# Performance work log

Hardware: AMD Instinct MI355X
Metric: run time of the kernel (lower is better)

## Reference

```python
"""Hybrid bidirectional encoder trunk: DEPTH layers shared by two request groups.

Each layer (pre-RMSNorm, plain residual adds):
  x += 1/2 * SwiGLU_1(RMSNorm(x))                       (macaron half-step FFN)
  h  = RMSNorm(x); p = h @ W_in                          (ONE combined input projection)
  three parallel token mixers on column slices of p:
    A  bidirectional Hyena (order 2): centred width-3 short conv, x1-gate, FFT long conv
       with implicit per-channel filters (forward + backward, length L), x0-gate
    B  grouped-query attention, per-head RMS q/k norm, 2-D axial rotary (row / column)
    C  differential attention with learned lambda and shared T5 relative-position bias
  each branch projected to D_MODEL, merged by per-channel sigmoid gates (from p),
  x += merged @ W_out                                    (ONE output projection)
  x += 1/2 * SwiGLU_2(RMSNorm(x))                       (macaron half-step FFN)
final RMSNorm.

Inputs : x_prompt (BATCH, SEQ, D_MODEL), x_sample (DEC_BATCH, DEC_SEQ, D_MODEL), weights.
Outputs: (y_prompt (BATCH, SEQ, D_MODEL), y_sample (DEC_BATCH, DEC_SEQ, D_MODEL)).
"""
import math
import jax, jax.numpy as jnp
from jax import lax

D_MODEL = 1024
BATCH = 4
SEQ = 8192
DEPTH = 2
DEC_BATCH = 1
DEC_SEQ = 16384

GRID_W = 64
Q_BLOCK = 128
NORM_EPS = 1e-6
D_FF = 2816
D_HY = 512
HY_IN = 3 * D_HY
SHORT_CONV = 3
POS_BANDS = 16
POS_EMB = 1 + 2 * POS_BANDS
FILT_HID = 64
DECAY_TARGET = 1e-2
FAST_DECAY_PCT = 0.3
SLOW_DECAY_PCT = 1.5
HEAD_DIM = 64
N_Q_HEADS = 8
N_KV_HEADS = 2
GQA_GROUP = N_Q_HEADS // N_KV_HEADS
D_GQA = N_Q_HEADS * HEAD_DIM
D_GQA_KV = N_KV_HEADS * HEAD_DIM
ROPE_THETA = 10000.0
N_DIFF_HEADS = 4
D_DIFF = N_DIFF_HEADS * 2 * HEAD_DIM
DIFF_SUBLN_EPS = 1e-5
N_BUCKETS = 32
MAX_DISTANCE = 128
N_BRANCHES = 3
D_BRANCH = 512
OFF_HY = 0
OFF_GQ = OFF_HY + HY_IN
OFF_GK = OFF_GQ + D_GQA
OFF_GV = OFF_GK + D_GQA_KV
OFF_DQ = OFF_GV + D_GQA_KV
OFF_DK = OFF_DQ + D_DIFF
OFF_DV = OFF_DK + D_DIFF
OFF_GATE = OFF_DV + D_DIFF
IN_COLS = OFF_GATE + N_BRANCHES * D_MODEL


F32 = jnp.float32


def rms_norm(x, g, eps=NORM_EPS):
    xf = x.astype(F32)
    y = xf * lax.rsqrt(jnp.mean(xf * xf, axis=-1, keepdims=True) + eps)
    return (y * g.astype(F32)).astype(x.dtype)


def swiglu_ffn(x, norm_g, w_in, w_out):
    h = rms_norm(x, norm_g)
    gate, up = jnp.split(h @ w_in, 2, axis=-1)
    return (jax.nn.silu(gate) * up) @ w_out


def short_conv(u, w, b):
    up = jnp.pad(u, ((0, 0), (1, 1), (0, 0)))
    return up[:, :-2] * w[0] + up[:, 1:-1] * w[1] + up[:, 2:] * w[2] + b


def hyena_kernel(L, w1, b1, w2, b2, w3, freq):
    """Implicit bidirectional filter, returned as a length-2L circular kernel (2L, D_HY)."""
    t = jnp.linspace(0.0, 1.0, L, dtype=F32)[:, None]
    band = jnp.linspace(1e-4, POS_BANDS - 1, POS_BANDS, dtype=F32)
    ang = (2.0 * math.pi / L) * jnp.arange(L, dtype=F32)[:, None] * band[None, :]
    feats = jnp.concatenate([t, jnp.cos(ang), -jnp.sin(ang)], axis=-1)
    fr = freq.astype(F32)
    h = jnp.sin(fr * (feats @ w1.astype(F32) + b1.astype(F32)))
    h = jnp.sin(fr * (h @ w2.astype(F32) + b2.astype(F32)))
    h = h @ w3.astype(F32)
    max_decay = math.log(DECAY_TARGET) / FAST_DECAY_PCT
    min_decay = math.log(DECAY_TARGET) / SLOW_DECAY_PCT
    deltas = jnp.linspace(min_decay, max_decay, D_HY, dtype=F32)
    decay = jnp.exp(-t * jnp.abs(deltas)[None, :])
    h_fwd = h[:, :D_HY] * decay
    h_bwd = h[:, D_HY:] * decay
    return jnp.concatenate([h_fwd, jnp.zeros((1, D_HY), F32), h_bwd[:0:-1]], axis=0)


def hyena_mixer(u, conv_w, conv_b, kernel, skip):
    L = u.shape[1]
    u = short_conv(u, conv_w, conv_b)
    x0, x1, v = jnp.split(u, 3, axis=-1)
    z = (v * x1).astype(F32)
    n = 2 * L
    zf = jnp.fft.rfft(z, n=n, axis=1)
    kf = jnp.fft.rfft(kernel, n=n, axis=0)
    y = jnp.fft.irfft(zf * kf[None], n=n, axis=1)[:, :L]
    y = y + z * skip.astype(F32)
    return x0 * y.astype(u.dtype)


def axial_rope_tables(L):
    rows = L // GRID_W
    row = jnp.repeat(jnp.arange(rows, dtype=F32), GRID_W)
    col = jnp.tile(jnp.arange(GRID_W, dtype=F32), rows)
    half = HEAD_DIM // 2
    inv = ROPE_THETA ** (-jnp.arange(0, half, 2, dtype=F32) / half)
    ang = jnp.concatenate([row[:, None] * inv, col[:, None] * inv], axis=-1)
    return jnp.cos(ang), jnp.sin(ang)


def apply_rope(x, cos, sin):
    shp = x.shape
    xr = x.astype(F32).reshape(shp[:-1] + (shp[-1] // 2, 2))
    c = cos[None, :, None, :]
    s = sin[None, :, None, :]
    a, b = xr[..., 0], xr[..., 1]
    out = jnp.stack([a * c - b * s, a * s + b * c], axis=-1).reshape(shp)
    return out.astype(x.dtype)


def t5_bucket(rel):
    nb = N_BUCKETS // 2
    max_exact = nb // 2
    ret = jnp.where(rel > 0, nb, 0)
    n = jnp.abs(rel)
    nf = jnp.maximum(n, 1).astype(F32)
    large = max_exact + (jnp.log(nf / max_exact) / math.log(MAX_DISTANCE / max_exact)
                         * (nb - max_exact)).astype(jnp.int32)
    large = jnp.minimum(large, nb - 1)
    return ret + jnp.where(n < max_exact, n, large)


def sweep_query_blocks(block_fn, qs):
    """Apply block_fn(start, *q_blocks) to consecutive 128-query blocks; qs are (B, L, ...)."""
    B, L = qs[0].shape[:2]
    nb = L // Q_BLOCK
    blocks = tuple(jnp.moveaxis(q.reshape((B, nb, Q_BLOCK) + q.shape[2:]), 1, 0) for q in qs)
    starts = jnp.arange(nb, dtype=jnp.int32) * Q_BLOCK
    out = lax.map(lambda a: block_fn(a[0], *a[1]), (starts, blocks))
    return jnp.moveaxis(out, 0, 1).reshape((B, L) + out.shape[3:])


def gqa_mixer(q, k, v, q_norm, k_norm, cos, sin):
    B, L = q.shape[:2]
    q = q.reshape(B, L, N_Q_HEADS, HEAD_DIM)
    k = k.reshape(B, L, N_KV_HEADS, HEAD_DIM)
    v = v.reshape(B, L, N_KV_HEADS, HEAD_DIM)
    q = apply_rope(rms_norm(q, q_norm), cos, sin) * (HEAD_DIM ** -0.5)
    k = apply_rope(rms_norm(k, k_norm), cos, sin)
    q = q.reshape(B, L, N_KV_HEADS, GQA_GROUP, HEAD_DIM)

    def block(start, qb):
        s = jnp.einsum('bqhgd,bkhd->bhgqk', qb, k).astype(F32)
        p = jax.nn.softmax(s, axis=-1).astype(v.dtype)
        return jnp.einsum('bhgqk,bkhd->bqhgd', p, v)

    o = sweep_query_blocks(block, (q,))
    return o.reshape(B, L, D_GQA)


def diff_mixer(q, k, v, lam_params, subln_g, rel_bias, lam_init):
    B, L = q.shape[:2]
    q = q.reshape(B, L, N_DIFF_HEADS, 2, HEAD_DIM) * (HEAD_DIM ** -0.5)
    k = k.reshape(B, L, N_DIFF_HEADS, 2, HEAD_DIM)
    v = v.reshape(B, L, N_DIFF_HEADS, 2 * HEAD_DIM)
    lp = lam_params.astype(F32)
    lam = jnp.exp(jnp.sum(lp[0] * lp[1])) - jnp.exp(jnp.sum(lp[2] * lp[3])) + lam_init
    kpos = jnp.arange(L, dtype=jnp.int32)
    table = rel_bias.astype(F32)

    def block(start, qb):
        qpos = start + jnp.arange(Q_BLOCK, dtype=jnp.int32)
        bucket = t5_bucket(kpos[None, :] - qpos[:, None])
        bias = jnp.moveaxis(table[bucket], -1, 0)
        s = jnp.einsum('bqhcd,bkhcd->bchqk', qb, k).astype(F32) + bias
        p = jax.nn.softmax(s, axis=-1)
        a = (p[:, 0] - lam * p[:, 1]).astype(v.dtype)
        return jnp.einsum('bhqk,bkhe->bqhe', a, v)

    o = sweep_query_blocks(block, (q,))
    o = rms_norm(o, subln_g, DIFF_SUBLN_EPS) * (1.0 - lam_init)
    return o.reshape(B, L, D_DIFF)


def encoder_trunk(x, P):
    L = x.shape[1]
    cos, sin = axial_rope_tables(L)
    for l in range(DEPTH):
        x = x + 0.5 * swiglu_ffn(x, P["ffn1_norm"][l], P["ffn1_w_in"][l], P["ffn1_w_out"][l])
        h = rms_norm(x, P["mix_norm"][l])
        p = h @ P["w_in"][l]
        kernel = hyena_kernel(L, P["hy_filt_w1"][l], P["hy_filt_b1"][l], P["hy_filt_w2"][l],
                              P["hy_filt_b2"][l], P["hy_filt_w3"][l], P["hy_filt_freq"][l])
        y_hy = hyena_mixer(p[..., OFF_HY:OFF_GQ], P["hy_conv_w"][l], P["hy_conv_b"][l],
                           kernel, P["hy_skip"][l])
        y_gqa = gqa_mixer(p[..., OFF_GQ:OFF_GK], p[..., OFF_GK:OFF_GV], p[..., OFF_GV:OFF_DQ],
                          P["gqa_q_norm"][l], P["gqa_k_norm"][l], cos, sin)
        lam_init = 0.8 - 0.6 * math.exp(-0.3 * l)
        y_diff = diff_mixer(p[..., OFF_DQ:OFF_DK], p[..., OFF_DK:OFF_DV], p[..., OFF_DV:OFF_GATE],
                            P["diff_lambda"][l], P["diff_subln"][l], P["rel_bias"], lam_init)
        gates = jax.nn.sigmoid(p[..., OFF_GATE:].astype(F32)).astype(x.dtype)
        wb = P["w_branch"][l]
        merged = (gates[..., 0:D_MODEL] * (y_hy @ wb[0])
                  + gates[..., D_MODEL:2 * D_MODEL] * (y_gqa @ wb[1])
                  + gates[..., 2 * D_MODEL:3 * D_MODEL] * (y_diff @ wb[2]))
        x = x + merged @ P["w_out"][l]
        x = x + 0.5 * swiglu_ffn(x, P["ffn2_norm"][l], P["ffn2_w_in"][l], P["ffn2_w_out"][l])
    return rms_norm(x, P["final_norm"])


def setup_inputs(seed: int = 0) -> dict:
    key = jax.random.key(seed)
    ks = jax.random.split(key, 32)

    def nrm(k, shape, scale):
        return jax.random.normal(k, shape, F32) * scale

    def gain(k, shape):
        return 1.0 + 0.02 * jax.random.normal(k, shape, F32)

    return {
        "x_prompt": nrm(ks[0], (BATCH, SEQ, D_MODEL), 1.0),
        "x_sample": nrm(ks[1], (DEC_BATCH, DEC_SEQ, D_MODEL), 1.0),
        "ffn1_norm": gain(ks[2], (DEPTH, D_MODEL)),
        "ffn1_w_in": nrm(ks[3], (DEPTH, D_MODEL, 2 * D_FF), D_MODEL ** -0.5),
        "ffn1_w_out": nrm(ks[4], (DEPTH, D_FF, D_MODEL), D_FF ** -0.5),
        "mix_norm": gain(ks[5], (DEPTH, D_MODEL)),
        "w_in": nrm(ks[6], (DEPTH, D_MODEL, IN_COLS), D_MODEL ** -0.5),
        "hy_conv_w": nrm(ks[7], (DEPTH, SHORT_CONV, HY_IN), SHORT_CONV ** -0.5),
        "hy_conv_b": nrm(ks[8], (DEPTH, HY_IN), 0.02),
        "hy_filt_w1": nrm(ks[9], (DEPTH, POS_EMB, FILT_HID), POS_EMB ** -0.5),
        "hy_filt_b1": nrm(ks[10], (DEPTH, FILT_HID), 0.02),
        "hy_filt_w2": nrm(ks[11], (DEPTH, FILT_HID, FILT_HID), FILT_HID ** -0.5),
        "hy_filt_b2": nrm(ks[12], (DEPTH, FILT_HID), 0.02),
        "hy_filt_w3": nrm(ks[13], (DEPTH, FILT_HID, 2 * D_HY), 0.05 * FILT_HID ** -0.5),
        "hy_filt_freq": gain(ks[14], (DEPTH, FILT_HID)),
        "hy_skip": nrm(ks[15], (DEPTH, D_HY), 1.0),
        "gqa_q_norm": gain(ks[16], (DEPTH, HEAD_DIM)),
        "gqa_k_norm": gain(ks[17], (DEPTH, HEAD_DIM)),
        "diff_lambda": nrm(ks[18], (DEPTH, 4, HEAD_DIM), 0.1),
        "diff_subln": gain(ks[19], (DEPTH, 2 * HEAD_DIM)),
        "rel_bias": nrm(ks[20], (N_BUCKETS, N_DIFF_HEADS), 0.5),
        "w_branch": nrm(ks[21], (DEPTH, N_BRANCHES, D_BRANCH, D_MODEL), D_BRANCH ** -0.5),
        "w_out": nrm(ks[22], (DEPTH, D_MODEL, D_MODEL), D_MODEL ** -0.5),
        "ffn2_norm": gain(ks[23], (DEPTH, D_MODEL)),
        "ffn2_w_in": nrm(ks[24], (DEPTH, D_MODEL, 2 * D_FF), D_MODEL ** -0.5),
        "ffn2_w_out": nrm(ks[25], (DEPTH, D_FF, D_MODEL), D_FF ** -0.5),
        "final_norm": gain(ks[26], (D_MODEL,)),
    }


def reference(x_prompt, x_sample, ffn1_norm, ffn1_w_in, ffn1_w_out, mix_norm, w_in,
              hy_conv_w, hy_conv_b, hy_filt_w1, hy_filt_b1, hy_filt_w2, hy_filt_b2,
              hy_filt_w3, hy_filt_freq, hy_skip, gqa_q_norm, gqa_k_norm, diff_lambda,
              diff_subln, rel_bias, w_branch, w_out, ffn2_norm, ffn2_w_in, ffn2_w_out,
              final_norm):
    params = {
        "ffn1_norm": ffn1_norm, "ffn1_w_in": ffn1_w_in, "ffn1_w_out": ffn1_w_out,
        "mix_norm": mix_norm, "w_in": w_in,
        "hy_conv_w": hy_conv_w, "hy_conv_b": hy_conv_b,
        "hy_filt_w1": hy_filt_w1, "hy_filt_b1": hy_filt_b1, "hy_filt_w2": hy_filt_w2,
        "hy_filt_b2": hy_filt_b2, "hy_filt_w3": hy_filt_w3, "hy_filt_freq": hy_filt_freq,
        "hy_skip": hy_skip, "gqa_q_norm": gqa_q_norm, "gqa_k_norm": gqa_k_norm,
        "diff_lambda": diff_lambda, "diff_subln": diff_subln, "rel_bias": rel_bias,
        "w_branch": w_branch, "w_out": w_out,
        "ffn2_norm": ffn2_norm, "ffn2_w_in": ffn2_w_in, "ffn2_w_out": ffn2_w_out,
        "final_norm": final_norm,
    }
    y_prompt = encoder_trunk(x_prompt, params)
    y_sample = encoder_trunk(x_sample, params)
    return (y_prompt, y_sample)
```

## Files before the change

### kernel.hip

```cpp
#include <hip/hip_runtime.h>
#include <hip/hip_cooperative_groups.h>
#include <stdint.h>
#include <cstdio>
namespace cg = cooperative_groups;

typedef unsigned short u16;
typedef __attribute__((ext_vector_type(8))) short bf16x8;
typedef __attribute__((ext_vector_type(16))) float f32x16;
typedef __attribute__((ext_vector_type(4))) float f32x4;
typedef __attribute__((ext_vector_type(4))) unsigned u32x4;
typedef __attribute__((ext_vector_type(2))) unsigned u32x2;
typedef __attribute__((ext_vector_type(2))) __bf16 bf2_t;
typedef __attribute__((ext_vector_type(2))) float f2_t;
#define DI __device__ __forceinline__
#define MFMA(a, b, c) __builtin_amdgcn_mfma_f32_32x32x16_bf16((a), (b), (c), 0, 0, 0)

constexpr int DM = 1024, DFF = 2816, INC = 6912, TCH = 16384, NTOK = 49152;
constexpr int OFF_GQ = 1536, OFF_GK = 2048, OFF_GV = 2176, OFF_DQ = 2304, OFF_DK = 2816, OFF_DV = 3328, OFF_GATE = 3840;
constexpr float LOG2E = 1.4426950408889634f;

constexpr size_t SZ_F1IN = (size_t)5632 * 1024 * 2, SZ_F1OUT = (size_t)1024 * 2816 * 2, SZ_WIN = (size_t)6912 * 1024 * 2,
                 SZ_WBR = (size_t)3 * 1024 * 512 * 2, SZ_WOUT = (size_t)1024 * 1024 * 2;
constexpr size_t O_F1IN = 0, O_F1OUT = O_F1IN + SZ_F1IN, O_WIN = O_F1OUT + SZ_F1OUT, O_WBR = O_WIN + SZ_WIN, O_WOUT = O_WBR + SZ_WBR,
                 O_F2IN = O_WOUT + SZ_WOUT, O_F2OUT = O_F2IN + SZ_F1IN, O_FILT8 = O_F2OUT + SZ_F1OUT,
                 O_FILT16 = O_FILT8 + (size_t)512 * 16384 * 2, O_MISC = O_FILT16 + (size_t)512 * 32768 * 2,
                 O_P = O_MISC + 65536, O_HN = O_P + (size_t)TCH * INC * 2, O_ZT = O_HN + (size_t)TCH * 1024 * 2,
                 O_YT = O_ZT + (size_t)TCH * 512 * 2, O_DIFFO = O_YT + (size_t)TCH * 512 * 2, O_VTG = O_DIFFO + (size_t)TCH * 1024 * 2,
                 O_VTD = O_VTG + (size_t)TCH * 128 * 2, O_YHY = O_VTD + (size_t)TCH * 512 * 2, O_YGQ = O_YHY + (size_t)TCH * 512 * 2,
                 O_YDF = O_YGQ + (size_t)TCH * 512 * 2, O_END = O_YDF + (size_t)TCH * 512 * 2;
static_assert(O_END <= (size_t)536870912, "workspace overflow");
constexpr int SMEM_BYTES = 61440;
#define REP_GEMM 1
#define REP_ATTN 1
#define REP_HY 1
#define REP_SMALL 1
#define REP_SYNC 1
#define GSYNC() do { for (int rs_ = 0; rs_ < REP_SYNC; ++rs_) xcd_barrier(xb); } while (0)


#define XB_TMO      128
#define XB_XCNT(j)  (256  + 64 * (j))
#define XB_XSUB(j)  (1280 + 64 * (j))
#define XB_XGEN(j)  (2304 + 64 * (j))
#define XB_TOP      3328
#define XB_TOPGEN   3392
#define XCD_BAR_WORDS 3456
#define XB_SPIN_CAP (1u << 21)
#define LAS __attribute__((address_space(3)))
DI unsigned xb_ld(unsigned* p)              { return __hip_atomic_load(p, __ATOMIC_RELAXED, __HIP_MEMORY_SCOPE_AGENT); }
DI unsigned xb_add(unsigned* p, unsigned v) { return __hip_atomic_fetch_add(p, v, __ATOMIC_RELAXED, __HIP_MEMORY_SCOPE_AGENT); }
DI unsigned xb_xcc_id() { return (unsigned)__builtin_amdgcn_s_getreg((3 << 11) | 20) & 0xFu; }
#define XB_SPIN(cond, bar) do { unsigned _sp = 0; while (cond) { __builtin_amdgcn_s_sleep(1); \
    if ((++_sp & 255u) == 0u) { if (xb_ld(&(bar)[XB_TMO])) break; if (_sp > XB_SPIN_CAP) { atomicAdd(&(bar)[XB_TMO], 1u); break; } } } } while (0)
struct XcdBarrier { unsigned* bar; unsigned x; volatile LAS unsigned* st; };
DI XcdBarrier xcd_barrier_post(unsigned* bar, volatile LAS unsigned* st) {
  XcdBarrier b; b.bar = bar; b.x = xb_xcc_id(); b.st = st;
  if (threadIdx.x == 0) (void)xb_add(&bar[XB_XCNT(b.x)], 1u);
  return b;
}
DI void xcd_barrier_complete(unsigned* bar, unsigned x, unsigned& nloc, unsigned& nx) {
  const unsigned G = gridDim.x * gridDim.y * gridDim.z;
  unsigned sum, cnt, mine, sp = 0u;
  for (;;) {
    sum = 0u; cnt = 0u; mine = 0u;
#pragma unroll
    for (unsigned j = 0; j < 16; ++j) { const unsigned c = xb_ld(&bar[XB_XCNT(j)]); sum += c; cnt += (c > 0u) ? 1u : 0u; mine = (j == x) ? c : mine; }
    if (sum == G) break;
    __builtin_amdgcn_s_sleep(1);
    if ((++sp & 255u) == 0u) { if (xb_ld(&bar[XB_TMO])) break; if (sp > XB_SPIN_CAP) { atomicAdd(&bar[XB_TMO], 1u); break; } }
  }
  nloc = mine > 0u ? mine : 1u; nx = cnt > 0u ? cnt : 1u;
}
DI void xcd_barrier(const XcdBarrier& b) {
  asm volatile("s_waitcnt vmcnt(0)" ::: "memory");
  __syncthreads();
  if (threadIdx.x == 0) {
    unsigned* bar = b.bar;
    __builtin_amdgcn_s_waitcnt(0);
    unsigned nloc = b.st[0], nx = b.st[1];
    if (nloc == 0u) { xcd_barrier_complete(bar, b.x, nloc, nx); b.st[0] = nloc; b.st[1] = nx; }
    const unsigned old = xb_add(&bar[XB_XSUB(b.x)], 1u);
    const unsigned gen = old / nloc;
    if (old + 1u == (gen + 1u) * nloc) {
      __builtin_amdgcn_fence(__ATOMIC_RELEASE, "agent");
      asm volatile("s_waitcnt vmcnt(0)" ::: "memory");
      const unsigned og = xb_add(&bar[XB_TOP], 1u);
      const unsigned tg = og / nx;
      if (og + 1u == (tg + 1u) * nx) xb_add(&bar[XB_TOPGEN], 1u);
      else XB_SPIN(xb_ld(&bar[XB_TOPGEN]) == tg, bar);
      __builtin_amdgcn_fence(__ATOMIC_ACQUIRE, "agent");
      xb_add(&bar[XB_XGEN(b.x)], 1u);
      asm volatile("s_waitcnt vmcnt(0)" ::: "memory");
    } else {
      XB_SPIN(xb_ld(&bar[XB_XGEN(b.x)]) == gen, bar);
      __builtin_amdgcn_fence(__ATOMIC_ACQUIRE, "agent");
      asm volatile("s_waitcnt vmcnt(0)" ::: "memory");
    }
  }
  __syncthreads();
}
constexpr size_t O_BAR = O_MISC + 16384;

struct Params {
  const float* x_prompt; const float* x_sample;
  const float* ffn1_norm; const float* ffn1_w_in; const float* ffn1_w_out; const float* mix_norm; const float* w_in;
  const float* hy_conv_w; const float* hy_conv_b; const float* hy_w1; const float* hy_b1; const float* hy_w2; const float* hy_b2;
  const float* hy_w3; const float* hy_freq; const float* hy_skip;
  const float* gqa_q_norm; const float* gqa_k_norm; const float* diff_lambda; const float* diff_subln; const float* rel_bias;
  const float* w_branch; const float* w_out; const float* ffn2_norm; const float* ffn2_w_in; const float* ffn2_w_out; const float* final_norm;
  float* out; char* ws;
};

DI unsigned pack2(float a, float b) { f2_t v = {a, b}; bf2_t r = __builtin_convertvector(v, bf2_t); return __builtin_bit_cast(unsigned, r); }
DI u16 f2bf(float a) { return (u16)(pack2(a, 0.f) & 0xffffu); }
DI float bf2f(u16 v) { return __uint_as_float(((unsigned)v) << 16); }
DI float bflo(unsigned v) { return __uint_as_float(v << 16); }
DI float bfhi(unsigned v) { return __uint_as_float(v & 0xffff0000u); }
DI int otid() { int t = threadIdx.x; asm volatile("" : "+v"(t)); return t; }
DI int crow(int reg, int h) { return (reg & 3) + 8 * (reg >> 2) + 4 * h; }
DI float wave_sum(float v) {
  v += __shfl_xor(v, 32); v += __shfl_xor(v, 16); v += __shfl_xor(v, 8); v += __shfl_xor(v, 4); v += __shfl_xor(v, 2); v += __shfl_xor(v, 1);
  return v;
}
DI float half_sum(float v) {
  v += __shfl_xor(v, 16); v += __shfl_xor(v, 8); v += __shfl_xor(v, 4); v += __shfl_xor(v, 2); v += __shfl_xor(v, 1);
  return v;
}

DI void convT_tile(const float* __restrict__ src, int K, int N, u16* __restrict__ dst, int kt, int nt, int perm_half, char* smem) {
  float* t = (float*)smem;
  const int tid = otid();
  __syncthreads();
  {
    const int col = tid & 63, r0 = tid >> 6;
#pragma unroll
    for (int i = 0; i < 16; ++i) { int row = r0 + 4 * i; t[row * 65 + col] = src[(size_t)(kt * 64 + row) * N + nt * 64 + col]; }
  }
  __syncthreads();
  {
    const int nl = tid >> 2, kq = tid & 3;
    int n = nt * 64 + nl;
    if (perm_half > 0) { if (n < perm_half) n = (n >> 5) * 64 + (n & 31); else { int j = n - perm_half; n = (j >> 5) * 64 + 32 + (j & 31); } }
    u32x4 o0, o1;
#pragma unroll
    for (int i = 0; i < 4; ++i) {
      o0[i] = pack2(t[(kq * 16 + 2 * i) * 65 + nl], t[(kq * 16 + 2 * i + 1) * 65 + nl]);
      o1[i] = pack2(t[(kq * 16 + 8 + 2 * i) * 65 + nl], t[(kq * 16 + 8 + 2 * i + 1) * 65 + nl]);
    }
    u16* d = dst + (size_t)n * K + kt * 64 + kq * 16;
    *(u32x4*)d = o0; *(u32x4*)(d + 8) = o1;
  }
}

DI void filter_item(const Params& P, int layer, int L, int tb, u16* __restrict__ G, char* smem) {
  float* h1 = (float*)smem;
  float* h2 = h1 + 64 * 65;
  const int tid = otid(), lane = tid & 63, w = tid >> 6;
  const float* w1 = P.hy_w1 + layer * 33 * 64; const float* b1 = P.hy_b1 + layer * 64;
  const float* w2 = P.hy_w2 + layer * 64 * 64; const float* b2 = P.hy_b2 + layer * 64;
  const float* w3 = P.hy_w3 + layer * 64 * 1024; const float* fr = P.hy_freq + layer * 64;
  const int t = tb * 64 + lane;
  const float tl = (float)t / (float)(L - 1);
  __syncthreads();
  {
    float a[16];
#pragma unroll
    for (int u = 0; u < 16; ++u) a[u] = b1[w * 16 + u] + tl * w1[w * 16 + u];
    const float base = (float)(2.0 * 3.14159265358979323846 / (double)L) * (float)t;
    for (int b = 0; b < 16; ++b) {
      const float band = 1e-4f + (float)b * ((15.0f - 1e-4f) / 15.0f);
      const float ang = base * band;
      const float cs = cosf(ang), sn = -sinf(ang);
#pragma unroll
      for (int u = 0; u < 16; ++u) a[u] += cs * w1[(1 + b) * 64 + w * 16 + u] + sn * w1[(17 + b) * 64 + w * 16 + u];
    }
#pragma unroll
    for (int u = 0; u < 16; ++u) h1[lane * 65 + w * 16 + u] = sinf(fr[w * 16 + u] * a[u]);
  }
  __syncthreads();
  {
    float a[16];
#pragma unroll
    for (int u = 0; u < 16; ++u) a[u] = b2[w * 16 + u];
    for (int k = 0; k < 64; ++k) {
      const float hv = h1[lane * 65 + k];
#pragma unroll
      for (int u = 0; u < 16; ++u) a[u] += hv * w2[k * 64 + w * 16 + u];
    }
#pragma unroll
    for (int u = 0; u < 16; ++u) h2[lane * 65 + w * 16 + u] = sinf(fr[w * 16 + u] * a[u]);
  }
  __syncthreads();
  const float min_decay = -3.0701134573253946f, max_decay = -15.350567286626973f;
  for (int og = 0; og < 64; ++og) {
    const int o = w * 256 + og * 4;
    float a0 = 0.f, a1 = 0.f, a2 = 0.f, a3 = 0.f;
#pragma unroll 4
    for (int k = 0; k < 64; ++k) {
      const float hv = h2[lane * 65 + k];
      const f32x4 wv = *(const f32x4*)(w3 + k * 1024 + o);
      a0 += hv * wv[0]; a1 += hv * wv[1]; a2 += hv * wv[2]; a3 += hv * wv[3];
    }
    float av[4] = {a0, a1, a2, a3};
#pragma unroll
    for (int q = 0; q < 4; ++q) {
      const int oo = o + q; const int ch = oo & 511;
      const float delta = min_decay + (float)ch * ((max_decay - min_decay) / 511.0f);
      const float val = av[q] * expf(-tl * fabsf(delta));
      u16* Gc = G + (size_t)ch * (2 * L);
      if (oo < 512) Gc[L - t] = f2bf(val);
      else { if (t >= 1) Gc[L + t] = f2bf(val); else Gc[0] = 0; }
    }
  }
}

DI void norm_row_bf16(const float* __restrict__ x, const float* __restrict__ g, u16* __restrict__ out, int lane) {
  f32x4 v[4]; float ss = 0.f;
#pragma unroll
  for (int i = 0; i < 4; ++i) { v[i] = *(const f32x4*)(x + lane * 4 + 256 * i); ss += v[i][0] * v[i][0] + v[i][1] * v[i][1] + v[i][2] * v[i][2] + v[i][3] * v[i][3]; }
  ss = wave_sum(ss);
  const float rs = rsqrtf(ss * (1.0f / 1024.0f) + 1e-6f);
#pragma unroll
  for (int i = 0; i < 4; ++i) {
    const f32x4 gg = *(const f32x4*)(g + lane * 4 + 256 * i);
    u32x2 o; o[0] = pack2(v[i][0] * rs * gg[0], v[i][1] * rs * gg[1]); o[1] = pack2(v[i][2] * rs * gg[2], v[i][3] * rs * gg[3]);
    *(u32x2*)(out + lane * 4 + 256 * i) = o;
  }
}
DI void norm_row_f32_inplace(float* __restrict__ x, const float* __restrict__ g, int lane) {
  f32x4 v[4]; float ss = 0.f;
#pragma unroll
  for (int i = 0; i < 4; ++i) { v[i] = *(const f32x4*)(x + lane * 4 + 256 * i); ss += v[i][0] * v[i][0] + v[i][1] * v[i][1] + v[i][2] * v[i][2] + v[i][3] * v[i][3]; }
  ss = wave_sum(ss);
  const float rs = rsqrtf(ss * (1.0f / 1024.0f) + 1e-6f);
#pragma unroll
  for (int i = 0; i < 4; ++i) {
    const f32x4 gg = *(const f32x4*)(g + lane * 4 + 256 * i);
    f32x4 o; o[0] = v[i][0] * rs * gg[0]; o[1] = v[i][1] * rs * gg[1]; o[2] = v[i][2] * rs * gg[2]; o[3] = v[i][3] * rs * gg[3];
    *(f32x4*)(x + lane * 4 + 256 * i) = o;
  }
}

struct GemmArgs {
  const u16* A; int lda; const u16* Bt; int ldb; int K;
  u16* outb; int ldo; const float* xin; float* xout; float scale; const u16* gate; float* macc; int br;
};
enum { EPI_SWIGLU = 0, EPI_RESID = 1, EPI_PROJ = 2, EPI_MERGE = 3 };

template <int MODE>
DI void gemm_tile(const GemmArgs& g, int mt, int nt, char* smem) {
  const int tid = otid(), lane = tid & 63, w = tid >> 6, wm = w >> 1, wn = w & 1, r = lane & 31, h = lane >> 5;
  u16* As = (u16*)smem;
  u16* Bs = As + 2 * 256 * 40;
  const int m0 = mt * 256, n0 = nt * 128;
  f32x16 acc[4][2];
#pragma unroll
  for (int i = 0; i < 4; ++i)
#pragma unroll
    for (int j = 0; j < 2; ++j)
#pragma unroll
      for (int q = 0; q < 16; ++q) acc[i][j][q] = 0.f;
  const int lrow = tid >> 2, lcc = tid & 3;
  const u16* Ag = g.A + (size_t)(m0 + lrow) * g.lda + lcc * 8;
  const u16* Bg = g.Bt + (size_t)(n0 + lrow) * g.ldb + lcc * 8;
  u32x4 ra[4], rb[2];
  __syncthreads();
#pragma unroll
  for (int i = 0; i < 4; ++i) ra[i] = *(const u32x4*)(Ag + (size_t)(64 * i) * g.lda);
#pragma unroll
  for (int i = 0; i < 2; ++i) rb[i] = *(const u32x4*)(Bg + (size_t)(64 * i) * g.ldb);
#pragma unroll
  for (int i = 0; i < 4; ++i) *(u32x4*)(As + (lrow + 64 * i) * 40 + lcc * 8) = ra[i];
#pragma unroll
  for (int i = 0; i < 2; ++i) *(u32x4*)(Bs + (lrow + 64 * i) * 40 + lcc * 8) = rb[i];
  __syncthreads();
  const int nk = g.K >> 5;
  for (int kt = 0; kt < nk; ++kt) {
    const int buf = kt & 1;
    if (kt + 1 < nk) {
      const int k0 = (kt + 1) * 32;
#pragma unroll
      for (int i = 0; i < 4; ++i) ra[i] = *(const u32x4*)(Ag + (size_t)(64 * i) * g.lda + k0);
#pragma unroll
      for (int i = 0; i < 2; ++i) rb[i] = *(const u32x4*)(Bg + (size_t)(64 * i) * g.ldb + k0);
    }
    const u16* Ab = As + buf * (256 * 40); const u16* Bb = Bs + buf * (128 * 40);
#pragma unroll
    for (int s = 0; s < 2; ++s) {
      bf16x8 af[4], bfr[2];
#pragma unroll
      for (int i = 0; i < 4; ++i) af[i] = *(const bf16x8*)(Ab + (wm * 128 + 32 * i + r) * 40 + 16 * s + 8 * h);
#pragma unroll
      for (int j = 0; j < 2; ++j) bfr[j] = *(const bf16x8*)(Bb + (wn * 64 + 32 * j + r) * 40 + 16 * s + 8 * h);
#pragma unroll
      for (int i = 0; i < 4; ++i)
#pragma unroll
        for (int j = 0; j < 2; ++j) acc[i][j] = MFMA(af[i], bfr[j], acc[i][j]);
    }
    if (kt + 1 < nk) {
      u16* Aw = As + (buf ^ 1) * (256 * 40); u16* Bw = Bs + (buf ^ 1) * (128 * 40);
#pragma unroll
      for (int i = 0; i < 4; ++i) *(u32x4*)(Aw + (lrow + 64 * i) * 40 + lcc * 8) = ra[i];
#pragma unroll
      for (int i = 0; i < 2; ++i) *(u32x4*)(Bw + (lrow + 64 * i) * 40 + lcc * 8) = rb[i];
    }
    __syncthreads();
  }
  const int rb0 = m0 + wm * 128, cb0 = n0 + wn * 64;
  if (MODE == EPI_SWIGLU) {
    const int hc = (cb0 >> 1) + r;
#pragma unroll
    for (int i = 0; i < 4; ++i)
#pragma unroll
      for (int q = 0; q < 16; ++q) {
        const int row = rb0 + 32 * i + crow(q, h);
        const float gv = acc[i][0][q], uv = acc[i][1][q];
        g.outb[(size_t)row * g.ldo + hc] = f2bf(gv / (1.0f + __expf(-gv)) * uv);
      }
  } else if (MODE == EPI_RESID) {
#pragma unroll
    for (int i = 0; i < 4; ++i)
#pragma unroll
      for (int j = 0; j < 2; ++j)
#pragma unroll
        for (int q = 0; q < 16; ++q) {
          const size_t idx = (size_t)(rb0 + 32 * i + crow(q, h)) * DM + cb0 + 32 * j + r;
          g.xout[idx] = g.xin[idx] + g.scale * acc[i][j][q];
        }
  } else if (MODE == EPI_PROJ) {
    const bool sg = (n0 >= OFF_GATE);
#pragma unroll
    for (int i = 0; i < 4; ++i)
#pragma unroll
      for (int j = 0; j < 2; ++j)
#pragma unroll
        for (int q = 0; q < 16; ++q) {
          const size_t idx = (size_t)(rb0 + 32 * i + crow(q, h)) * g.ldo + cb0 + 32 * j + r;
          float v = acc[i][j][q];
          if (sg) v = 1.0f / (1.0f + __expf(-v));
          g.outb[idx] = f2bf(v);
        }
  } else {
#pragma unroll
    for (int i = 0; i < 4; ++i)
#pragma unroll
      for (int j = 0; j < 2; ++j)
#pragma unroll
        for (int q = 0; q < 16; ++q) {
          const int row = rb0 + 32 * i + crow(q, h), col = cb0 + 32 * j + r;
          const float gt = bf2f(g.gate[(size_t)row * INC + OFF_GATE + g.br * DM + col]);
          float v = gt * acc[i][j][q];
          const size_t idx = (size_t)row * DM + col;
          if (g.br > 0) v += g.macc[idx];
          if (g.br < 2) g.macc[idx] = v; else g.outb[idx] = f2bf(v);
        }
  }
}

DI void qk_prep_item(const Params& P, int layer, u16* __restrict__ p, int L, int it) {
  const int tid = otid(), lane = tid & 63, w = tid >> 6;
  const int u = it * 8 + w * 2 + (lane >> 5);
  const int tok = u / 10, hd = u - tok * 10;
  const int i = lane & 31;
  const int col0 = (hd < 8) ? (OFF_GQ + hd * 64) : (OFF_GK + (hd - 8) * 64);
  const float* gn = (hd < 8) ? (P.gqa_q_norm + layer * 64) : (P.gqa_k_norm + layer * 64);
  unsigned* ptr = (unsigned*)(p + (size_t)tok * INC + col0) + i;
  const unsigned v = *ptr;
  float a = bflo(v), b = bfhi(v);
  const float ss = half_sum(a * a + b * b);
  const float rs = rsqrtf(ss * (1.0f / 64.0f) + 1e-6f);
  a = a * rs * gn[2 * i]; b = b * rs * gn[2 * i + 1];
  const int tl = tok % L;
  const float pos = (i < 16) ? (float)(tl >> 6) : (float)(tl & 63);
  const int jj = i & 15;
  const float inv = powf(10000.0f, -(float)(2 * jj) / 32.0f);
  const float ang = pos * inv;
  const float c = cosf(ang), s = sinf(ang);
  *ptr = pack2(a * c - b * s, a * s + b * c);
}

DI void transpose_item(const Params& P, int layer, const u16* __restrict__ p, int L, int kind, int ct, int tt, u16* __restrict__ dst, char* smem) {
  u16* tile = (u16*)smem;
  const int tid = otid();
  const int t0 = tt * 64;
  const int seq = t0 / L, tl0 = t0 - seq * L;
  const int C = (kind == 0) ? 128 : 512;
  __syncthreads();
  {
    const int col = tid & 63, r0 = tid >> 6;
    const int cidx = ct * 64 + col;
    if (kind < 2) {
      const int off = (kind == 0 ? OFF_GV : OFF_DV) + cidx;
#pragma unroll
      for (int i = 0; i < 16; ++i) { const int row = r0 + 4 * i; tile[col * 72 + row] = p[(size_t)(t0 + row) * INC + off]; }
    } else {
      const float* cw = P.hy_conv_w + layer * 3 * 1536; const float* cb = P.hy_conv_b + layer * 1536;
      const int c1 = 512 + cidx, c2 = 1024 + cidx;
      const float w10 = cw[c1], w11 = cw[1536 + c1], w12 = cw[3072 + c1], b1 = cb[c1];
      const float w20 = cw[c2], w21 = cw[1536 + c2], w22 = cw[3072 + c2], b2 = cb[c2];
#pragma unroll
      for (int i = 0; i < 16; ++i) {
        const int row = r0 + 4 * i; const int tl = tl0 + row;
        const u16* pr = p + (size_t)(t0 + row) * INC;
        const float xm1 = (tl > 0) ? bf2f(pr[c1 - INC]) : 0.f, x0 = bf2f(pr[c1]), xp1 = (tl < L - 1) ? bf2f(pr[c1 + INC]) : 0.f;
        const float vm1 = (tl > 0) ? bf2f(pr[c2 - INC]) : 0.f, v0 = bf2f(pr[c2]), vp1 = (tl < L - 1) ? bf2f(pr[c2 + INC]) : 0.f;
        const float x1c = xm1 * w10 + x0 * w11 + xp1 * w12 + b1;
        const float vc = vm1 * w20 + v0 * w21 + vp1 * w22 + b2;
        tile[col * 72 + row] = f2bf(vc * x1c);
      }
    }
  }
  __syncthreads();
  {
    const int c = tid >> 2, q = tid & 3;
    const u32x4 a = *(const u32x4*)(tile + c * 72 + q * 16), b = *(const u32x4*)(tile + c * 72 + q * 16 + 8);
    u16* d = dst + ((size_t)seq * C + ct * 64 + c) * L + tl0 + q * 16;
    *(u32x4*)d = a; *(u32x4*)(d + 8) = b;
  }
}

template <int DV, bool BIAS>
DI void attn_tile(const u16* __restrict__ Qp, const u16* __restrict__ Kp, const u16* __restrict__ VTp, int L,
                  u16* __restrict__ Op, int ldo, int q0, const float* __restrict__ btab, char* smem) {
  constexpr int NDT = DV / 32;
  constexpr int VCH = DV / 32;
  constexpr int KS_SZ = 64 * 72, VS_SZ = DV * 68;
  u16* Ks = (u16*)smem;
  u16* Vs = Ks + 2 * KS_SZ;
  float* bt = (float*)(Vs + 2 * VS_SZ);
  const int tid = otid(), lane = tid & 63, w = tid >> 6, r = lane & 31, h = lane >> 5;
  const float sc = 0.125f * LOG2E;
  __syncthreads();
  if (BIAS) { for (int i = tid; i < 257; i += 256) bt[i] = btab[i]; }
  bf16x8 qf[4];
  {
    const u16* qrow = Qp + (size_t)(q0 + 32 * w + r) * INC + 8 * h;
#pragma unroll
    for (int s = 0; s < 4; ++s) qf[s] = *(const bf16x8*)(qrow + 16 * s);
  }
  const int qpos = q0 + 32 * w + r;
  f32x16 O[NDT];
#pragma unroll
  for (int d = 0; d < NDT; ++d)
#pragma unroll
    for (int q = 0; q < 16; ++q) O[d][q] = 0.f;
  float m = -INFINITY, l = 0.f;
  const int lrow = tid >> 3, lcc = tid & 7;
  u32x4 rk[2], rv[VCH];
  const u16* Kg = Kp + (size_t)lrow * INC + lcc * 8;
  const u16* Vg = VTp + (size_t)lrow * L + lcc * 8;
#pragma unroll
  for (int i = 0; i < 2; ++i) rk[i] = *(const u32x4*)(Kg + (size_t)(32 * i) * INC);
#pragma unroll
  for (int i = 0; i < VCH; ++i) rv[i] = *(const u32x4*)(Vg + (size_t)(32 * i) * L);
#pragma unroll
  for (int i = 0; i < 2; ++i) *(u32x4*)(Ks + (lrow + 32 * i) * 72 + lcc * 8) = rk[i];
#pragma unroll
  for (int i = 0; i < VCH; ++i) {
    u16* d = Vs + (lrow + 32 * i) * 68 + lcc * 8;
    u32x2 lo, hi; lo[0] = rv[i][0]; lo[1] = rv[i][1]; hi[0] = rv[i][2]; hi[1] = rv[i][3];
    *(u32x2*)d = lo; *(u32x2*)(d + 4) = hi;
  }
  __syncthreads();
  const int nkb = L >> 6;
  for (int kb = 0; kb < nkb; ++kb) {
    const int buf = kb & 1;
    if (kb + 1 < nkb) {
      const size_t ko = (size_t)(kb + 1) * 64;
#pragma unroll
      for (int i = 0; i < 2; ++i) rk[i] = *(const u32x4*)(Kg + (ko + 32 * i) * INC);
#pragma unroll
      for (int i = 0; i < VCH; ++i) rv[i] = *(const u32x4*)(Vg + (size_t)(32 * i) * L + ko);
    }
    const u16* Kb = Ks + buf * KS_SZ; const u16* Vb = Vs + buf * VS_SZ;
    f32x16 S[2];
#pragma unroll
    for (int kt = 0; kt < 2; ++kt) {
#pragma unroll
      for (int q = 0; q < 16; ++q) S[kt][q] = 0.f;
#pragma unroll
      for (int s = 0; s < 4; ++s) {
        const bf16x8 a = *(const bf16x8*)(Kb + (32 * kt + r) * 72 + 16 * s + 8 * h);
        S[kt] = MFMA(a, qf[s], S[kt]);
      }
    }
    if (BIAS) {
      const int kmin = kb * 64;
      if (kmin - (q0 + 127) >= 128) {
        const float cb = bt[256];
#pragma unroll
        for (int kt = 0; kt < 2; ++kt)
#pragma unroll
          for (int q = 0; q < 16; ++q) S[kt][q] = S[kt][q] * sc + cb;
      } else if (q0 - (kmin + 63) >= 128) {
        const float cb = bt[0];
#pragma unroll
        for (int kt = 0; kt < 2; ++kt)
#pragma unroll
          for (int q = 0; q < 16; ++q) S[kt][q] = S[kt][q] * sc + cb;
      } else {
#pragma unroll
        for (int kt = 0; kt < 2; ++kt)
#pragma unroll
          for (int q = 0; q < 16; ++q) {
            int rel = kmin + 32 * kt + crow(q, h) - qpos;
            rel = rel < -128 ? -128 : (rel > 128 ? 128 : rel);
            S[kt][q] = S[kt][q] * sc + bt[rel + 128];
          }
      }
    } else {
#pragma unroll
      for (int kt = 0; kt < 2; ++kt)
#pragma unroll
        for (int q = 0; q < 16; ++q) S[kt][q] *= sc;
    }
    float mx = S[0][0];
#pragma unroll
    for (int kt = 0; kt < 2; ++kt)
#pragma unroll
      for (int q = 0; q < 16; ++q) mx = fmaxf(mx, S[kt][q]);
    mx = fmaxf(mx, __shfl_xor(mx, 32));
    const float mn = fmaxf(m, mx);
    const float alpha = __builtin_amdgcn_exp2f(m - mn);
    m = mn;
    l *= alpha;
#pragma unroll
    for (int d = 0; d < NDT; ++d)
#pragma unroll
      for (int q = 0; q < 16; ++q) O[d][q] *= alpha;
    bf16x8 pf[2][2];
#pragma unroll
    for (int kt = 0; kt < 2; ++kt) {
#pragma unroll
      for (int q = 0; q < 16; ++q) { const float pv = __builtin_amdgcn_exp2f(S[kt][q] - mn); S[kt][q] = pv; l += pv; }
#pragma unroll
      for (int s = 0; s < 2; ++s) {
        u32x4 pk;
#pragma unroll
        for (int q = 0; q < 4; ++q) pk[q] = pack2(S[kt][8 * s + 2 * q], S[kt][8 * s + 2 * q + 1]);
        pf[kt][s] = __builtin_bit_cast(bf16x8, pk);
      }
    }
#pragma unroll
    for (int kt = 0; kt < 2; ++kt)
#pragma unroll
      for (int s = 0; s < 2; ++s)
#pragma unroll
        for (int d = 0; d < NDT; ++d) {
          const u16* vp = Vb + (32 * d + r) * 68 + 32 * kt + 16 * s + 4 * h;
          const u32x2 lo = *(const u32x2*)vp, hi = *(const u32x2*)(vp + 8);
          u32x4 av; av[0] = lo[0]; av[1] = lo[1]; av[2] = hi[0]; av[3] = hi[1];
          O[d] = MFMA(__builtin_bit_cast(bf16x8, av), pf[kt][s], O[d]);
        }
    if (kb + 1 < nkb) {
      u16* Kw = Ks + (buf ^ 1) * KS_SZ; u16* Vw = Vs + (buf ^ 1) * VS_SZ;
#pragma unroll
      for (int i = 0; i < 2; ++i) *(u32x4*)(Kw + (lrow + 32 * i) * 72 + lcc * 8) = rk[i];
#pragma unroll
      for (int i = 0; i < VCH; ++i) {
        u16* d = Vw + (lrow + 32 * i) * 68 + lcc * 8;
        u32x2 lo, hi; lo[0] = rv[i][0]; lo[1] = rv[i][1]; hi[0] = rv[i][2]; hi[1] = rv[i][3];
        *(u32x2*)d = lo; *(u32x2*)(d + 4) = hi;
      }
    }
    __syncthreads();
  }
  l += __shfl_xor(l, 32);
  const float inv = 1.0f / l;
  u16* orow = Op + (size_t)qpos * ldo;
#pragma unroll
  for (int d = 0; d < NDT; ++d)
#pragma unroll
    for (int g4 = 0; g4 < 4; ++g4) {
      u32x2 o; o[0] = pack2(O[d][4 * g4] * inv, O[d][4 * g4 + 1] * inv); o[1] = pack2(O[d][4 * g4 + 2] * inv, O[d][4 * g4 + 3] * inv);
      *(u32x2*)(orow + 32 * d + 8 * g4 + 4 * h) = o;
    }
}

DI void hyena_item(int c, const u16* __restrict__ G, const u16* __restrict__ zT, u16* __restrict__ yT, int nseq, int L, char* smem) {
  u16* zs = (u16*)smem;
  u16* fw = zs + 20480;
  const int tid = otid(), lane = tid & 63, w = tid >> 6, r = lane & 31, h = lane >> 5;
  const int ZL = L + 2048;
  __syncthreads();
  for (int q = 0; q < nseq; ++q) {
    const u16* src = zT + ((size_t)q * 512 + c) * L;
    u16* dst = zs + q * ZL;
    const u32x4 zero = {0u, 0u, 0u, 0u};
    for (int i = tid; i < 128; i += 256) { *(u32x4*)(dst + i * 8) = zero; *(u32x4*)(dst + 1024 + L + i * 8) = zero; }
    for (int i = tid; i < (L >> 3); i += 256) *(u32x4*)(dst + 1024 + i * 8) = *(const u32x4*)(src + i * 8);
  }
  int tq[4], tJ[4];
#pragma unroll
  for (int i = 0; i < 4; ++i) { if (nseq == 2) { tq[i] = i & 1; tJ[i] = 2 * w + (i >> 1); } else { tq[i] = 0; tJ[i] = 4 * w + i; } }
  f32x16 acc[4];
#pragma unroll
  for (int i = 0; i < 4; ++i)
#pragma unroll
    for (int q = 0; q < 16; ++q) acc[i][q] = 0.f;
  const int E0 = -L + 16, ELAST = L - 32;
  const int npass = (2 * L - 32 + 8191) / 8192;
  const u16* Gc = G + (size_t)c * (2 * L);
  for (int ps = 0; ps < npass; ++ps) {
    const int ea = E0 + 8192 * ps, eb = ea + 8192;
    const int wb = L - eb - 16;
    __syncthreads();
    for (int i = tid; i < 1032; i += 256) {
      const int gi = wb + i * 8;
      u32x4 v = {0u, 0u, 0u, 0u};
      if (gi >= 0 && gi < 2 * L) v = *(const u32x4*)(Gc + gi);
      *(u32x4*)(fw + i * 8) = v;
    }
    __syncthreads();
    const int eend = (eb - 16 < ELAST) ? (eb - 16) : ELAST;
    for (int e = ea; e <= eend; e += 16) {
      bool in[4]; bool any = false;
#pragma unroll
      for (int i = 0; i < 4; ++i) { in[i] = (e >= 1024 * tJ[i] - L + 16) && (e <= 1024 * tJ[i] + 992); any = any || in[i]; }
      if (!any) continue;
      const int idx0 = L - e - r + 8 * h - wb;
      bf16x8 a;
#pragma unroll
      for (int j = 0; j < 8; ++j) a[j] = (short)fw[idx0 + j];
#pragma unroll
      for (int i = 0; i < 4; ++i) {
        if (in[i]) {
          const bf16x8 b = *(const bf16x8*)(zs + tq[i] * ZL + 1024 + 1024 * tJ[i] + 32 * r - e + 8 * h);
          acc[i] = MFMA(a, b, acc[i]);
        }
      }
    }
  }
#pragma unroll
  for (int i = 0; i < 4; ++i) {
    u16* dst = yT + ((size_t)tq[i] * 512 + c) * L + 1024 * tJ[i] + 32 * r + 4 * h;
#pragma unroll
    for (int g4 = 0; g4 < 4; ++g4) {
      u32x2 o; o[0] = pack2(acc[i][4 * g4], acc[i][4 * g4 + 1]); o[1] = pack2(acc[i][4 * g4 + 2], acc[i][4 * g4 + 3]);
      *(u32x2*)(dst + 8 * g4) = o;
    }
  }
}

DI void diff_post_item(const Params& P, int layer, float lam, float lam_init, const u16* __restrict__ dO, u16* __restrict__ ydf, int it) {
  const int tid = otid(), lane = tid & 63, w = tid >> 6;
  const int u = it * 8 + w * 2 + (lane >> 5);
  const int i = lane & 31;
  const u32x2 a = *(const u32x2*)(dO + (size_t)u * 256 + 4 * i);
  const u32x2 b = *(const u32x2*)(dO + (size_t)u * 256 + 128 + 4 * i);
  float o[4];
  o[0] = bflo(a[0]) - lam * bflo(b[0]); o[1] = bfhi(a[0]) - lam * bfhi(b[0]);
  o[2] = bflo(a[1]) - lam * bflo(b[1]); o[3] = bfhi(a[1]) - lam * bfhi(b[1]);
  const float ss = half_sum(o[0] * o[0] + o[1] * o[1] + o[2] * o[2] + o[3] * o[3]);
  const float rs = rsqrtf(ss * (1.0f / 128.0f) + 1e-5f) * (1.0f - lam_init);
  const float* g = P.diff_subln + layer * 128 + 4 * i;
  u32x2 ov; ov[0] = pack2(o[0] * rs * g[0], o[1] * rs * g[1]); ov[1] = pack2(o[2] * rs * g[2], o[3] * rs * g[3]);
  *(u32x2*)(ydf + (size_t)u * 128 + 4 * i) = ov;
}
DI void hyena_post_item(const Params& P, int layer, const u16* __restrict__ p, int L, const u16* __restrict__ yT, const u16* __restrict__ zT,
                        int ct, int tt, u16* __restrict__ yhy, char* smem) {
  float* tile = (float*)smem;
  const int tid = otid();
  const int t0 = tt * 64; const int seq = t0 / L, tl0 = t0 - seq * L;
  __syncthreads();
  {
    const int tcol = tid & 63, c0 = tid >> 6;
#pragma unroll
    for (int i = 0; i < 16; ++i) {
      const int cc = c0 + 4 * i; const int c = ct * 64 + cc;
      const size_t gi = ((size_t)seq * 512 + c) * L + tl0 + tcol;
      tile[cc * 65 + tcol] = bf2f(yT[gi]) + bf2f(zT[gi]) * P.hy_skip[layer * 512 + c];
    }
  }
  __syncthreads();
  {
    const int col = tid & 63, r0 = tid >> 6; const int c = ct * 64 + col;
    const float* cw = P.hy_conv_w + layer * 3 * 1536; const float* cb = P.hy_conv_b + layer * 1536;
    const float w0 = cw[c], w1 = cw[1536 + c], w2 = cw[3072 + c], b0 = cb[c];
#pragma unroll
    for (int i = 0; i < 16; ++i) {
      const int row = r0 + 4 * i; const int tl = tl0 + row;
      const u16* pr = p + (size_t)(t0 + row) * INC + c;
      const float xm1 = (tl > 0) ? bf2f(pr[-INC]) : 0.f, x0 = bf2f(pr[0]), xp1 = (tl < L - 1) ? bf2f(pr[INC]) : 0.f;
      const float x0c = xm1 * w0 + x0 * w1 + xp1 * w2 + b0;
      yhy[(size_t)(t0 + row) * 512 + c] = f2bf(x0c * tile[col * 65 + row]);
    }
  }
}

__global__ void __launch_bounds__(256, 2) fwd_megakernel(Params P) {
  cg::grid_group grid = cg::this_grid();
  __shared__ __attribute__((aligned(16))) char smem[SMEM_BYTES];
  __shared__ uint4 xb_words;
  const int tid = threadIdx.x, lane = tid & 63, w = tid >> 6;
  const int nb = gridDim.x, bid = blockIdx.x;
  char* ws = P.ws;
  if (tid == 0) xb_words = make_uint4(0u, 0u, 0u, 0u);
  __syncthreads();
  XcdBarrier xb = xcd_barrier_post((unsigned*)(ws + O_BAR), (volatile LAS unsigned*)&xb_words);
  u16* Wf1in = (u16*)(ws + O_F1IN); u16* Wf1out = (u16*)(ws + O_F1OUT); u16* Win = (u16*)(ws + O_WIN); u16* Wbr = (u16*)(ws + O_WBR);
  u16* Wout = (u16*)(ws + O_WOUT); u16* Wf2in = (u16*)(ws + O_F2IN); u16* Wf2out = (u16*)(ws + O_F2OUT);
  u16* filt8 = (u16*)(ws + O_FILT8); u16* filt16 = (u16*)(ws + O_FILT16);
  float* misc = (float*)(ws + O_MISC);
  u16* pbuf = (u16*)(ws + O_P); u16* hid = pbuf; u16* hn = (u16*)(ws + O_HN); u16* merged = hn;
  u16* zT = (u16*)(ws + O_ZT); u16* yT = (u16*)(ws + O_YT); u16* dO = (u16*)(ws + O_DIFFO); float* macc = (float*)(ws + O_ZT);
  u16* vtg = (u16*)(ws + O_VTG); u16* vtd = (u16*)(ws + O_VTD);
  u16* yhy = (u16*)(ws + O_YHY); u16* ygq = (u16*)(ws + O_YGQ); u16* ydf = (u16*)(ws + O_YDF);

  for (int layer = 0; layer < 2; ++layer) {
    {
      const int n1 = 16 * 88, n2 = 44 * 16, n3 = 16 * 108, n4 = 3 * 8 * 16, n5 = 16 * 16;
      const int nconv = n1 + n2 + n3 + n4 + n5 + n1 + n2;
      const int nfilt = 128 + 256;
      const int total = nconv + nfilt + 1;
      for (int it = bid; it < total; it += nb) {
        int t = it;
        if (t < nfilt) {
          const bool big = t < 256;
          filter_item(P, layer, big ? 16384 : 8192, big ? t : t - 256, big ? filt16 : filt8, smem);
          continue;
        }
        t -= nfilt;
        if (t < n1) { convT_tile(P.ffn1_w_in + (size_t)layer * 1024 * 5632, 1024, 5632, Wf1in, t / 88, t % 88, 2816, smem); continue; } t -= n1;
        if (t < n2) { convT_tile(P.ffn1_w_out + (size_t)layer * 2816 * 1024, 2816, 1024, Wf1out, t / 16, t % 16, 0, smem); continue; } t -= n2;
        if (t < n3) { convT_tile(P.w_in + (size_t)layer * 1024 * 6912, 1024, 6912, Win, t / 108, t % 108, 0, smem); continue; } t -= n3;
        if (t < n4) { const int br = t / 128, tt = t % 128;
          convT_tile(P.w_branch + ((size_t)layer * 3 + br) * 512 * 1024, 512, 1024, Wbr + (size_t)br * 1024 * 512, tt / 16, tt % 16, 0, smem); continue; } t -= n4;
        if (t < n5) { convT_tile(P.w_out + (size_t)layer * 1024 * 1024, 1024, 1024, Wout, t / 16, t % 16, 0, smem); continue; } t -= n5;
        if (t < n1) { convT_tile(P.ffn2_w_in + (size_t)layer * 1024 * 5632, 1024, 5632, Wf2in, t / 88, t % 88, 2816, smem); continue; } t -= n1;
        if (t < n2) { convT_tile(P.ffn2_w_out + (size_t)layer * 2816 * 1024, 2816, 1024, Wf2out, t / 16, t % 16, 0, smem); continue; } t -= n2;
        if (tid < 2) {
          const float* lp = P.diff_lambda + tid * 256;
          float s1 = 0.f, s2 = 0.f;
          for (int i = 0; i < 64; ++i) { s1 += lp[i] * lp[64 + i]; s2 += lp[128 + i] * lp[192 + i]; }
          const float lam_init = 0.8f - 0.6f * expf(-0.3f * (float)tid);
          misc[tid] = expf(s1) - expf(s2) + lam_init;
        }
        for (int i = tid; i < 4 * 257; i += 256) {
          const int hh = i / 257, idx = i % 257; const int rel = idx - 128; const int n = rel < 0 ? -rel : rel;
          int b;
          if (n < 8) b = n; else { int lg = 8 + (int)(logf((float)n / 8.0f) / 2.772588722239781f * 8.0f); b = lg < 15 ? lg : 15; }
          if (rel > 0) b += 16;
          misc[64 + i] = P.rel_bias[b * 4 + hh] * LOG2E;
        }
      }
    }
    if (layer == 0) grid.sync(); else GSYNC();
    const float lam = misc[layer];
    const float lam_init = 0.8f - 0.6f * expf(-0.3f * (float)layer);

    for (int ch = 0; ch < 3; ++ch) {
      const int nseq = (ch < 2) ? 2 : 1, L = (ch < 2) ? 8192 : 16384;
      const float* xin0 = (ch < 2) ? (P.x_prompt + (size_t)ch * TCH * DM) : P.x_sample;
      float* xres = P.out + (size_t)ch * TCH * DM;
      const float* xcur = (layer == 0) ? xin0 : xres;
      const u16* filt = (ch < 2) ? filt8 : filt16;

      for (int rp = 0; rp < REP_SMALL; ++rp) for (int it = bid; it < TCH / 4; it += nb) { const int row = it * 4 + w; norm_row_bf16(xcur + (size_t)row * DM, P.ffn1_norm + layer * DM, hn + (size_t)row * DM, lane); }
      GSYNC();
      { GemmArgs g{}; g.A = hn; g.lda = DM; g.Bt = Wf1in; g.ldb = DM; g.K = DM; g.outb = hid; g.ldo = DFF;
        for (int rp = 0; rp < REP_GEMM; ++rp) for (int it = bid; it < 64 * 44; it += nb) gemm_tile<EPI_SWIGLU>(g, it / 44, it % 44, smem); }
      GSYNC();
      { GemmArgs g{}; g.A = hid; g.lda = DFF; g.Bt = Wf1out; g.ldb = DFF; g.K = DFF; g.xin = xcur; g.xout = xres; g.scale = 0.5f;
        for (int rp = 0; rp < REP_GEMM; ++rp) { if (rp > 0) { g.xin = xres; g.scale = 0.f; } for (int it = bid; it < 64 * 8; it += nb) gemm_tile<EPI_RESID>(g, it / 8, it % 8, smem); } }
      GSYNC();
      for (int rp = 0; rp < REP_SMALL; ++rp) for (int it = bid; it < TCH / 4; it += nb) { const int row = it * 4 + w; norm_row_bf16(xres + (size_t)row * DM, P.mix_norm + layer * DM, hn + (size_t)row * DM, lane); }
      GSYNC();
      { GemmArgs g{}; g.A = hn; g.lda = DM; g.Bt = Win; g.ldb = DM; g.K = DM; g.outb = pbuf; g.ldo = INC;
        for (int rp = 0; rp < REP_GEMM; ++rp) for (int it = bid; it < 64 * 54; it += nb) gemm_tile<EPI_PROJ>(g, it / 54, it % 54, smem); }
      GSYNC();
      {
        const int nqk = TCH * 10 / 8, ntr = 256 * 18;
        for (int it = bid; it < nqk + ntr; it += nb) {
          if (it < nqk) { qk_prep_item(P, layer, pbuf, L, it); continue; }
          const int t = it - nqk; const int tt = t / 18, cc = t % 18;
          if (cc < 2) transpose_item(P, layer, pbuf, L, 0, cc, tt, vtg, smem);
          else if (cc < 10) transpose_item(P, layer, pbuf, L, 1, cc - 2, tt, vtd, smem);
          else transpose_item(P, layer, pbuf, L, 2, cc - 10, tt, zT, smem);
        }
      }
      GSYNC();
      {
        const int nqt = L / 128;
        const int ndiff = nseq * 8 * nqt, ngqa = nseq * 8 * nqt, nhy = 512;
        const int nrep = (REP_ATTN > REP_HY) ? REP_ATTN : REP_HY;
        for (int rp = 0; rp < nrep; ++rp) for (int it = bid; it < ndiff + ngqa + nhy; it += nb) {
          if (it < ndiff + ngqa ? (rp >= REP_ATTN) : (rp >= REP_HY)) continue;
          if (it < ndiff) {
            const int qt = it % nqt; const int hc = (it / nqt) & 7; const int seq = it / (nqt * 8);
            const int hh = hc >> 1, cc = hc & 1;
            const size_t tb = (size_t)seq * L;
            attn_tile<128, true>(pbuf + tb * INC + OFF_DQ + hc * 64, pbuf + tb * INC + OFF_DK + hc * 64,
                                 vtd + ((size_t)seq * 512 + hh * 128) * L, L,
                                 dO + tb * 1024 + (hh * 2 + cc) * 128, 1024, qt * 128, misc + 64 + hh * 257, smem);
          } else if (it < ndiff + ngqa) {
            const int t = it - ndiff;
            const int qt = t % nqt; const int hd = (t / nqt) & 7; const int seq = t / (nqt * 8);
            const int kvh = hd >> 2;
            const size_t tb = (size_t)seq * L;
            attn_tile<64, false>(pbuf + tb * INC + OFF_GQ + hd * 64, pbuf + tb * INC + OFF_GK + kvh * 64,
                                 vtg + ((size_t)seq * 128 + kvh * 64) * L, L,
                                 ygq + tb * 512 + hd * 64, 512, qt * 128, nullptr, smem);
          } else {
            hyena_item(it - ndiff - ngqa, filt, zT, yT, nseq, L, smem);
          }
        }
      }
      GSYNC();
      {
        const int ndp = TCH * 4 / 8, nhp = 256 * 8;
        for (int rp = 0; rp < REP_SMALL; ++rp) for (int it = bid; it < ndp + nhp; it += nb) {
          if (it < ndp) diff_post_item(P, layer, lam, lam_init, dO, ydf, it);
          else { const int t = it - ndp; hyena_post_item(P, layer, pbuf, L, yT, zT, t % 8, t / 8, yhy, smem); }
        }
      }
      GSYNC();
      {
        for (int rp = 0; rp < REP_GEMM; ++rp) for (int it = bid; it < 64 * 8; it += nb) {
          for (int br = 0; br < 3; ++br) {
            GemmArgs g{}; g.A = (br == 0) ? yhy : (br == 1 ? ygq : ydf); g.lda = 512; g.Bt = Wbr + (size_t)br * 1024 * 512; g.ldb = 512; g.K = 512;
            g.gate = pbuf; g.macc = macc; g.outb = merged; g.br = br;
            gemm_tile<EPI_MERGE>(g, it / 8, it % 8, smem);
          }
        }
      }
      GSYNC();
      { GemmArgs g{}; g.A = merged; g.lda = DM; g.Bt = Wout; g.ldb = DM; g.K = DM; g.xin = xres; g.xout = xres; g.scale = 1.0f;
        for (int rp = 0; rp < REP_GEMM; ++rp) { if (rp > 0) { g.xin = xres; g.scale = 0.f; } for (int it = bid; it < 64 * 8; it += nb) gemm_tile<EPI_RESID>(g, it / 8, it % 8, smem); } }
      GSYNC();
      for (int rp = 0; rp < REP_SMALL; ++rp) for (int it = bid; it < TCH / 4; it += nb) { const int row = it * 4 + w; norm_row_bf16(xres + (size_t)row * DM, P.ffn2_norm + layer * DM, hn + (size_t)row * DM, lane); }
      GSYNC();
      { GemmArgs g{}; g.A = hn; g.lda = DM; g.Bt = Wf2in; g.ldb = DM; g.K = DM; g.outb = hid; g.ldo = DFF;
        for (int rp = 0; rp < REP_GEMM; ++rp) for (int it = bid; it < 64 * 44; it += nb) gemm_tile<EPI_SWIGLU>(g, it / 44, it % 44, smem); }
      GSYNC();
      { GemmArgs g{}; g.A = hid; g.lda = DFF; g.Bt = Wf2out; g.ldb = DFF; g.K = DFF; g.xin = xres; g.xout = xres; g.scale = 0.5f;
        for (int rp = 0; rp < REP_GEMM; ++rp) { if (rp > 0) { g.xin = xres; g.scale = 0.f; } for (int it = bid; it < 64 * 8; it += nb) gemm_tile<EPI_RESID>(g, it / 8, it % 8, smem); } }
      GSYNC();
    }
  }
  for (int it = bid; it < NTOK / 4; it += nb) { const int row = it * 4 + w; norm_row_f32_inplace(P.out + (size_t)row * DM, P.final_norm, lane); }
}

extern "C" void kernel_launch(void* const* d_in, const int* in_sizes, int n_in, void* d_out, int out_size, void* d_ws, size_t ws_size,
                              hipStream_t stream) {
  static int grid_blocks = 0;
  if (!grid_blocks) {
    int dev = 0, cus = 0, per_cu = 0;
    (void)hipGetDevice(&dev);
    (void)hipDeviceGetAttribute(&cus, hipDeviceAttributeMultiprocessorCount, dev);
    (void)hipOccupancyMaxActiveBlocksPerMultiprocessor(&per_cu, fwd_megakernel, 256, 0);
    if (per_cu < 1) per_cu = 1;
    if (per_cu > 2) per_cu = 2;
    grid_blocks = cus * per_cu;
  }
  Params p{};
  const float* const* in = (const float* const*)d_in;
  p.x_prompt = in[0]; p.x_sample = in[1]; p.ffn1_norm = in[2]; p.ffn1_w_in = in[3]; p.ffn1_w_out = in[4]; p.mix_norm = in[5]; p.w_in = in[6];
  p.hy_conv_w = in[7]; p.hy_conv_b = in[8]; p.hy_w1 = in[9]; p.hy_b1 = in[10]; p.hy_w2 = in[11]; p.hy_b2 = in[12]; p.hy_w3 = in[13];
  p.hy_freq = in[14]; p.hy_skip = in[15]; p.gqa_q_norm = in[16]; p.gqa_k_norm = in[17]; p.diff_lambda = in[18]; p.diff_subln = in[19];
  p.rel_bias = in[20]; p.w_branch = in[21]; p.w_out = in[22]; p.ffn2_norm = in[23]; p.ffn2_w_in = in[24]; p.ffn2_w_out = in[25]; p.final_norm = in[26];
  p.out = (float*)d_out; p.ws = (char*)d_ws;
  void* args[] = {&p};
  (void)hipMemsetAsync((char*)d_ws + O_BAR, 0, XCD_BAR_WORDS * 4, stream);
  hipError_t e = hipLaunchCooperativeKernel((void*)fwd_megakernel, dim3(grid_blocks), dim3(256), args, 0, stream);
  if (e != hipSuccess) fprintf(stderr, "cooperative launch failed: %s (grid %d)\n", hipGetErrorString(e), grid_blocks);
}
```

Before: 24.76 ms.

## Use 512-thread blocks with 256x256 GEMM tiles and direct global-to-LDS loads

The megakernel now launches one 512-thread block per CU with 128 KB of shared memory. Non-GEMM phases split each block into two independent 256-thread groups, each with its own shared-memory slice. GEMMs use the whole block on 256x256 tiles with K-step 64, loaded through global_load_lds into XOR-swizzled LDS, plus an XCD-aware tile remap and paired bf16 stores via lane shuffles. This aims to raise arithmetic intensity and cut register-staged copies, at the cost of lower occupancy, fewer tiles per phase (worse load balance), and a full vmcnt wait each k-step.

```diff
diff --git a/kernel.hip b/kernel.hip
--- a/kernel.hip
+++ b/kernel.hip
@@ -29,12 +29,15 @@
                  O_VTD = O_VTG + (size_t)TCH * 128 * 2, O_YHY = O_VTD + (size_t)TCH * 512 * 2, O_YGQ = O_YHY + (size_t)TCH * 512 * 2,
                  O_YDF = O_YGQ + (size_t)TCH * 512 * 2, O_END = O_YDF + (size_t)TCH * 512 * 2;
 static_assert(O_END <= (size_t)536870912, "workspace overflow");
-constexpr int SMEM_BYTES = 61440;
+constexpr int SMEM_BYTES = 131072;
 #define REP_GEMM 1
 #define REP_ATTN 1
 #define REP_HY 1
 #define REP_SMALL 1
 #define REP_SYNC 1
+#define PHASE_IDS() const int t_ = otid(); const int lane = t_ & 63; const int grp = __builtin_amdgcn_readfirstlane(t_ >> 8); \
+  const int w = __builtin_amdgcn_readfirstlane((t_ >> 6) & 3); const int bid2 = bid * 2 + grp; char* smg = smem + grp * 61440; \
+  const int vb = (bid & 7) * (nb >> 3) + (bid >> 3); (void)lane; (void)w; (void)bid2; (void)smg; (void)vb
 #define GSYNC() do { for (int rs_ = 0; rs_ < REP_SYNC; ++rs_) xcd_barrier(xb); } while (0)
 
 
@@ -129,7 +132,7 @@
 
 DI void convT_tile(const float* __restrict__ src, int K, int N, u16* __restrict__ dst, int kt, int nt, int perm_half, char* smem) {
   float* t = (float*)smem;
-  const int tid = otid();
+  const int tid = otid() & 255;
   __syncthreads();
   {
     const int col = tid & 63, r0 = tid >> 6;
@@ -155,7 +158,7 @@
 DI void filter_item(const Params& P, int layer, int L, int tb, u16* __restrict__ G, char* smem) {
   float* h1 = (float*)smem;
   float* h2 = h1 + 64 * 65;
-  const int tid = otid(), lane = tid & 63, w = tid >> 6;
+  const int tid = otid() & 255, lane = tid & 63, w = __builtin_amdgcn_readfirstlane(tid >> 6);
   const float* w1 = P.hy_w1 + layer * 33 * 64; const float* b1 = P.hy_b1 + layer * 64;
   const float* w2 = P.hy_w2 + layer * 64 * 64; const float* b2 = P.hy_b2 + layer * 64;
   const float* w3 = P.hy_w3 + layer * 64 * 1024; const float* fr = P.hy_freq + layer * 64;
@@ -247,12 +250,19 @@
 };
 enum { EPI_SWIGLU = 0, EPI_RESID = 1, EPI_PROJ = 2, EPI_MERGE = 3 };
 
+DI void st_pair(u16* base, size_t ld, int row0, int col, int lane, float v0, float v1) {
+  const float send = (lane & 1) ? v0 : v1;
+  const float recv = __shfl_xor(send, 1);
+  if (lane & 1) *(unsigned*)(base + (size_t)(row0 + 1) * ld + col - 1) = pack2(recv, v1);
+  else          *(unsigned*)(base + (size_t)row0 * ld + col) = pack2(v0, recv);
+}
+
 template <int MODE>
 DI void gemm_tile(const GemmArgs& g, int mt, int nt, char* smem) {
-  const int tid = otid(), lane = tid & 63, w = tid >> 6, wm = w >> 1, wn = w & 1, r = lane & 31, h = lane >> 5;
-  u16* As = (u16*)smem;
-  u16* Bs = As + 2 * 256 * 40;
-  const int m0 = mt * 256, n0 = nt * 128;
+  const int tid = otid(), lane = tid & 63, w = __builtin_amdgcn_readfirstlane(tid >> 6), wm = w >> 2, wn = w & 3, r = lane & 31, h = lane >> 5;
+  char* As = smem;
+  char* Bs = smem + 65536;
+  const int m0 = mt * 256, n0 = nt * 256;
   f32x16 acc[4][2];
 #pragma unroll
   for (int i = 0; i < 4; ++i)
@@ -260,62 +270,56 @@
     for (int j = 0; j < 2; ++j)
 #pragma unroll
       for (int q = 0; q < 16; ++q) acc[i][j][q] = 0.f;
-  const int lrow = tid >> 2, lcc = tid & 3;
-  const u16* Ag = g.A + (size_t)(m0 + lrow) * g.lda + lcc * 8;
-  const u16* Bg = g.Bt + (size_t)(n0 + lrow) * g.ldb + lcc * 8;
-  u32x4 ra[4], rb[2];
-  __syncthreads();
-#pragma unroll
-  for (int i = 0; i < 4; ++i) ra[i] = *(const u32x4*)(Ag + (size_t)(64 * i) * g.lda);
-#pragma unroll
-  for (int i = 0; i < 2; ++i) rb[i] = *(const u32x4*)(Bg + (size_t)(64 * i) * g.ldb);
-#pragma unroll
-  for (int i = 0; i < 4; ++i) *(u32x4*)(As + (lrow + 64 * i) * 40 + lcc * 8) = ra[i];
-#pragma unroll
-  for (int i = 0; i < 2; ++i) *(u32x4*)(Bs + (lrow + 64 * i) * 40 + lcc * 8) = rb[i];
-  __syncthreads();
-  const int nk = g.K >> 5;
+  const int srow = tid >> 3, scc = (tid & 7) ^ ((tid >> 4) & 7);
+  const u16* Ag = g.A + (size_t)(m0 + srow) * g.lda + scc * 8;
+  const u16* Bg = g.Bt + (size_t)(n0 + srow) * g.ldb + scc * 8;
+#define GSTAGE(buf, k0)                                                                                                    \
+  do {                                                                                                                     \
+    _Pragma("unroll") for (int i_ = 0; i_ < 4; ++i_)                                                                       \
+      __builtin_amdgcn_global_load_lds((const unsigned*)(Ag + (size_t)(64 * i_) * g.lda + (k0)),                           \
+                                       (unsigned*)(As + (buf) * 32768 + tid * 16 + i_ * 8192), 16, 0, 0);                  \
+    _Pragma("unroll") for (int i_ = 0; i_ < 4; ++i_)                                                                       \
+      __builtin_amdgcn_global_load_lds((const unsigned*)(Bg + (size_t)(64 * i_) * g.ldb + (k0)),                           \
+                                       (unsigned*)(Bs + (buf) * 32768 + tid * 16 + i_ * 8192), 16, 0, 0);                  \
+  } while (0)
+  __syncthreads();
+  GSTAGE(0, 0);
+  asm volatile("s_waitcnt vmcnt(0)" ::: "memory");
+  __syncthreads();
+  const int nk = g.K >> 6;
+  const int arow = wm * 128 + r, brow = wn * 64 + r;
+  const int sw = (r >> 1) & 7;
   for (int kt = 0; kt < nk; ++kt) {
     const int buf = kt & 1;
-    if (kt + 1 < nk) {
-      const int k0 = (kt + 1) * 32;
-#pragma unroll
-      for (int i = 0; i < 4; ++i) ra[i] = *(const u32x4*)(Ag + (size_t)(64 * i) * g.lda + k0);
-#pragma unroll
-      for (int i = 0; i < 2; ++i) rb[i] = *(const u32x4*)(Bg + (size_t)(64 * i) * g.ldb + k0);
-    }
-    const u16* Ab = As + buf * (256 * 40); const u16* Bb = Bs + buf * (128 * 40);
-#pragma unroll
-    for (int s = 0; s < 2; ++s) {
+    if (kt + 1 < nk) GSTAGE(buf ^ 1, (kt + 1) * 64);
+    const char* Ab = As + buf * 32768; const char* Bb = Bs + buf * 32768;
+#pragma unroll
+    for (int s = 0; s < 4; ++s) {
       bf16x8 af[4], bfr[2];
-#pragma unroll
-      for (int i = 0; i < 4; ++i) af[i] = *(const bf16x8*)(Ab + (wm * 128 + 32 * i + r) * 40 + 16 * s + 8 * h);
-#pragma unroll
-      for (int j = 0; j < 2; ++j) bfr[j] = *(const bf16x8*)(Bb + (wn * 64 + 32 * j + r) * 40 + 16 * s + 8 * h);
+      const int co = ((2 * s + h) ^ sw) << 4;
+#pragma unroll
+      for (int i = 0; i < 4; ++i) af[i] = *(const bf16x8*)(Ab + (arow + 32 * i) * 128 + co);
+#pragma unroll
+      for (int j = 0; j < 2; ++j) bfr[j] = *(const bf16x8*)(Bb + (brow + 32 * j) * 128 + co);
 #pragma unroll
       for (int i = 0; i < 4; ++i)
 #pragma unroll
         for (int j = 0; j < 2; ++j) acc[i][j] = MFMA(af[i], bfr[j], acc[i][j]);
     }
-    if (kt + 1 < nk) {
-      u16* Aw = As + (buf ^ 1) * (256 * 40); u16* Bw = Bs + (buf ^ 1) * (128 * 40);
-#pragma unroll
-      for (int i = 0; i < 4; ++i) *(u32x4*)(Aw + (lrow + 64 * i) * 40 + lcc * 8) = ra[i];
-#pragma unroll
-      for (int i = 0; i < 2; ++i) *(u32x4*)(Bw + (lrow + 64 * i) * 40 + lcc * 8) = rb[i];
-    }
+    asm volatile("s_waitcnt vmcnt(0)" ::: "memory");
     __syncthreads();
   }
+#undef GSTAGE
   const int rb0 = m0 + wm * 128, cb0 = n0 + wn * 64;
   if (MODE == EPI_SWIGLU) {
     const int hc = (cb0 >> 1) + r;
 #pragma unroll
     for (int i = 0; i < 4; ++i)
 #pragma unroll
-      for (int q = 0; q < 16; ++q) {
+      for (int q = 0; q < 16; q += 2) {
         const int row = rb0 + 32 * i + crow(q, h);
-        const float gv = acc[i][0][q], uv = acc[i][1][q];
-        g.outb[(size_t)row * g.ldo + hc] = f2bf(gv / (1.0f + __expf(-gv)) * uv);
+        const float g0 = acc[i][0][q], u0 = acc[i][1][q], g1 = acc[i][0][q + 1], u1 = acc[i][1][q + 1];
+        st_pair(g.outb, g.ldo, row, hc, lane, g0 / (1.0f + __expf(-g0)) * u0, g1 / (1.0f + __expf(-g1)) * u1);
       }
   } else if (MODE == EPI_RESID) {
 #pragma unroll
@@ -334,11 +338,10 @@
 #pragma unroll
       for (int j = 0; j < 2; ++j)
 #pragma unroll
-        for (int q = 0; q < 16; ++q) {
-          const size_t idx = (size_t)(rb0 + 32 * i + crow(q, h)) * g.ldo + cb0 + 32 * j + r;
-          float v = acc[i][j][q];
-          if (sg) v = 1.0f / (1.0f + __expf(-v));
-          g.outb[idx] = f2bf(v);
+        for (int q = 0; q < 16; q += 2) {
+          float v0 = acc[i][j][q], v1 = acc[i][j][q + 1];
+          if (sg) { v0 = 1.0f / (1.0f + __expf(-v0)); v1 = 1.0f / (1.0f + __expf(-v1)); }
+          st_pair(g.outb, g.ldo, rb0 + 32 * i + crow(q, h), cb0 + 32 * j + r, lane, v0, v1);
         }
   } else {
 #pragma unroll
@@ -357,8 +360,10 @@
   }
 }
 
+DI void tile_map(int t, int NT, int& mt, int& nt) { const int gs = 8 * NT; const int gm = t / gs, rem = t - gm * gs; mt = gm * 8 + (rem & 7); nt = rem >> 3; }
+
 DI void qk_prep_item(const Params& P, int layer, u16* __restrict__ p, int L, int it) {
-  const int tid = otid(), lane = tid & 63, w = tid >> 6;
+  const int tid = otid() & 255, lane = tid & 63, w = __builtin_amdgcn_readfirstlane(tid >> 6);
   const int u = it * 8 + w * 2 + (lane >> 5);
   const int tok = u / 10, hd = u - tok * 10;
   const int i = lane & 31;
@@ -381,7 +386,7 @@
 
 DI void transpose_item(const Params& P, int layer, const u16* __restrict__ p, int L, int kind, int ct, int tt, u16* __restrict__ dst, char* smem) {
   u16* tile = (u16*)smem;
-  const int tid = otid();
+  const int tid = otid() & 255;
   const int t0 = tt * 64;
   const int seq = t0 / L, tl0 = t0 - seq * L;
   const int C = (kind == 0) ? 128 : 512;
@@ -428,7 +433,7 @@
   u16* Ks = (u16*)smem;
   u16* Vs = Ks + 2 * KS_SZ;
   float* bt = (float*)(Vs + 2 * VS_SZ);
-  const int tid = otid(), lane = tid & 63, w = tid >> 6, r = lane & 31, h = lane >> 5;
+  const int tid = otid() & 255, lane = tid & 63, w = __builtin_amdgcn_readfirstlane(tid >> 6), r = lane & 31, h = lane >> 5;
   const float sc = 0.125f * LOG2E;
   __syncthreads();
   if (BIAS) { for (int i = tid; i < 257; i += 256) bt[i] = btab[i]; }
@@ -580,7 +585,7 @@
 DI void hyena_item(int c, const u16* __restrict__ G, const u16* __restrict__ zT, u16* __restrict__ yT, int nseq, int L, char* smem) {
   u16* zs = (u16*)smem;
   u16* fw = zs + 20480;
-  const int tid = otid(), lane = tid & 63, w = tid >> 6, r = lane & 31, h = lane >> 5;
+  const int tid = otid() & 255, lane = tid & 63, w = __builtin_amdgcn_readfirstlane(tid >> 6), r = lane & 31, h = lane >> 5;
   const int ZL = L + 2048;
   __syncthreads();
   for (int q = 0; q < nseq; ++q) {
@@ -643,7 +648,7 @@
 }
 
 DI void diff_post_item(const Params& P, int layer, float lam, float lam_init, const u16* __restrict__ dO, u16* __restrict__ ydf, int it) {
-  const int tid = otid(), lane = tid & 63, w = tid >> 6;
+  const int tid = otid() & 255, lane = tid & 63, w = __builtin_amdgcn_readfirstlane(tid >> 6);
   const int u = it * 8 + w * 2 + (lane >> 5);
   const int i = lane & 31;
   const u32x2 a = *(const u32x2*)(dO + (size_t)u * 256 + 4 * i);
@@ -660,7 +665,7 @@
 DI void hyena_post_item(const Params& P, int layer, const u16* __restrict__ p, int L, const u16* __restrict__ yT, const u16* __restrict__ zT,
                         int ct, int tt, u16* __restrict__ yhy, char* smem) {
   float* tile = (float*)smem;
-  const int tid = otid();
+  const int tid = otid() & 255;
   const int t0 = tt * 64; const int seq = t0 / L, tl0 = t0 - seq * L;
   __syncthreads();
   {
@@ -688,14 +693,13 @@
   }
 }
 
-__global__ void __launch_bounds__(256, 2) fwd_megakernel(Params P) {
+__global__ void __launch_bounds__(512) fwd_megakernel(Params P) {
   cg::grid_group grid = cg::this_grid();
   __shared__ __attribute__((aligned(16))) char smem[SMEM_BYTES];
   __shared__ uint4 xb_words;
-  const int tid = threadIdx.x, lane = tid & 63, w = tid >> 6;
-  const int nb = gridDim.x, bid = blockIdx.x;
+  const int nb = gridDim.x, bid = blockIdx.x, nb2 = nb * 2;
   char* ws = P.ws;
-  if (tid == 0) xb_words = make_uint4(0u, 0u, 0u, 0u);
+  if (threadIdx.x == 0) xb_words = make_uint4(0u, 0u, 0u, 0u);
   __syncthreads();
   XcdBarrier xb = xcd_barrier_post((unsigned*)(ws + O_BAR), (volatile LAS unsigned*)&xb_words);
   u16* Wf1in = (u16*)(ws + O_F1IN); u16* Wf1out = (u16*)(ws + O_F1OUT); u16* Win = (u16*)(ws + O_WIN); u16* Wbr = (u16*)(ws + O_WBR);
@@ -708,27 +712,31 @@
   u16* yhy = (u16*)(ws + O_YHY); u16* ygq = (u16*)(ws + O_YGQ); u16* ydf = (u16*)(ws + O_YDF);
 
   for (int layer = 0; layer < 2; ++layer) {
+    { PHASE_IDS();
     {
       const int n1 = 16 * 88, n2 = 44 * 16, n3 = 16 * 108, n4 = 3 * 8 * 16, n5 = 16 * 16;
       const int nconv = n1 + n2 + n3 + n4 + n5 + n1 + n2;
       const int nfilt = 128 + 256;
-      const int total = nconv + nfilt + 1;
-      for (int it = bid; it < total; it += nb) {
+      const int total = nconv + nfilt;
+      for (int it = bid2; it < total; it += nb2) {
         int t = it;
         if (t < nfilt) {
           const bool big = t < 256;
-          filter_item(P, layer, big ? 16384 : 8192, big ? t : t - 256, big ? filt16 : filt8, smem);
+          filter_item(P, layer, big ? 16384 : 8192, big ? t : t - 256, big ? filt16 : filt8, smg);
           continue;
         }
         t -= nfilt;
-        if (t < n1) { convT_tile(P.ffn1_w_in + (size_t)layer * 1024 * 5632, 1024, 5632, Wf1in, t / 88, t % 88, 2816, smem); continue; } t -= n1;
-        if (t < n2) { convT_tile(P.ffn1_w_out + (size_t)layer * 2816 * 1024, 2816, 1024, Wf1out, t / 16, t % 16, 0, smem); continue; } t -= n2;
-        if (t < n3) { convT_tile(P.w_in + (size_t)layer * 1024 * 6912, 1024, 6912, Win, t / 108, t % 108, 0, smem); continue; } t -= n3;
+        if (t < n1) { convT_tile(P.ffn1_w_in + (size_t)layer * 1024 * 5632, 1024, 5632, Wf1in, t / 88, t % 88, 2816, smg); continue; } t -= n1;
+        if (t < n2) { convT_tile(P.ffn1_w_out + (size_t)layer * 2816 * 1024, 2816, 1024, Wf1out, t / 16, t % 16, 0, smg); continue; } t -= n2;
+        if (t < n3) { convT_tile(P.w_in + (size_t)layer * 1024 * 6912, 1024, 6912, Win, t / 108, t % 108, 0, smg); continue; } t -= n3;
         if (t < n4) { const int br = t / 128, tt = t % 128;
-          convT_tile(P.w_branch + ((size_t)layer * 3 + br) * 512 * 1024, 512, 1024, Wbr + (size_t)br * 1024 * 512, tt / 16, tt % 16, 0, smem); continue; } t -= n4;
-        if (t < n5) { convT_tile(P.w_out + (size_t)layer * 1024 * 1024, 1024, 1024, Wout, t / 16, t % 16, 0, smem); continue; } t -= n5;
-        if (t < n1) { convT_tile(P.ffn2_w_in + (size_t)layer * 1024 * 5632, 1024, 5632, Wf2in, t / 88, t % 88, 2816, smem); continue; } t -= n1;
-        if (t < n2) { convT_tile(P.ffn2_w_out + (size_t)layer * 2816 * 1024, 2816, 1024, Wf2out, t / 16, t % 16, 0, smem); continue; } t -= n2;
+          convT_tile(P.w_branch + ((size_t)layer * 3 + br) * 512 * 1024, 512, 1024, Wbr + (size_t)br * 1024 * 512, tt / 16, tt % 16, 0, smg); continue; } t -= n4;
+        if (t < n5) { convT_tile(P.w_out + (size_t)layer * 1024 * 1024, 1024, 1024, Wout, t / 16, t % 16, 0, smg); continue; } t -= n5;
+        if (t < n1) { convT_tile(P.ffn2_w_in + (size_t)layer * 1024 * 5632, 1024, 5632, Wf2in, t / 88, t % 88, 2816, smg); continue; } t -= n1;
+        if (t < n2) { convT_tile(P.ffn2_w_out + (size_t)layer * 2816 * 1024, 2816, 1024, Wf2out, t / 16, t % 16, 0, smg); continue; } t -= n2;
+      }
+      if (bid == 0 && grp == 0) {
+        const int tid = t_;
         if (tid < 2) {
           const float* lp = P.diff_lambda + tid * 256;
           float s1 = 0.f, s2 = 0.f;
@@ -745,6 +753,7 @@
         }
       }
     }
+    }
     if (layer == 0) grid.sync(); else GSYNC();
     const float lam = misc[layer];
     const float lam_init = 0.8f - 0.6f * expf(-0.3f * (float)layer);
@@ -756,35 +765,48 @@
       const float* xcur = (layer == 0) ? xin0 : xres;
       const u16* filt = (ch < 2) ? filt8 : filt16;
 
-      for (int rp = 0; rp < REP_SMALL; ++rp) for (int it = bid; it < TCH / 4; it += nb) { const int row = it * 4 + w; norm_row_bf16(xcur + (size_t)row * DM, P.ffn1_norm + layer * DM, hn + (size_t)row * DM, lane); }
-      GSYNC();
+      { PHASE_IDS();
+      for (int rp = 0; rp < REP_SMALL; ++rp) for (int it = bid2; it < TCH / 4; it += nb2) { const int row = it * 4 + w; norm_row_bf16(xcur + (size_t)row * DM, P.ffn1_norm + layer * DM, hn + (size_t)row * DM, lane); }
+      }
+      GSYNC();
+      { PHASE_IDS();
       { GemmArgs g{}; g.A = hn; g.lda = DM; g.Bt = Wf1in; g.ldb = DM; g.K = DM; g.outb = hid; g.ldo = DFF;
-        for (int rp = 0; rp < REP_GEMM; ++rp) for (int it = bid; it < 64 * 44; it += nb) gemm_tile<EPI_SWIGLU>(g, it / 44, it % 44, smem); }
-      GSYNC();
+        for (int rp = 0; rp < REP_GEMM; ++rp) for (int it = vb; it < 64 * 22; it += nb) { int mt_, nt_; tile_map(it, 22, mt_, nt_); gemm_tile<EPI_SWIGLU>(g, mt_, nt_, smem); } }
+      }
+      GSYNC();
+      { PHASE_IDS();
       { GemmArgs g{}; g.A = hid; g.lda = DFF; g.Bt = Wf1out; g.ldb = DFF; g.K = DFF; g.xin = xcur; g.xout = xres; g.scale = 0.5f;
-        for (int rp = 0; rp < REP_GEMM; ++rp) { if (rp > 0) { g.xin = xres; g.scale = 0.f; } for (int it = bid; it < 64 * 8; it += nb) gemm_tile<EPI_RESID>(g, it / 8, it % 8, smem); } }
-      GSYNC();
-      for (int rp = 0; rp < REP_SMALL; ++rp) for (int it = bid; it < TCH / 4; it += nb) { const int row = it * 4 + w; norm_row_bf16(xres + (size_t)row * DM, P.mix_norm + layer * DM, hn + (size_t)row * DM, lane); }
-      GSYNC();
+        for (int rp = 0; rp < REP_GEMM; ++rp) { if (rp > 0) { g.xin = xres; g.scale = 0.f; } for (int it = vb; it < 64 * 4; it += nb) { int mt_, nt_; tile_map(it, 4, mt_, nt_); gemm_tile<EPI_RESID>(g, mt_, nt_, smem); } } }
+      }
+      GSYNC();
+      { PHASE_IDS();
+      for (int rp = 0; rp < REP_SMALL; ++rp) for (int it = bid2; it < TCH / 4; it += nb2) { const int row = it * 4 + w; norm_row_bf16(xres + (size_t)row * DM, P.mix_norm + layer * DM, hn + (size_t)row * DM, lane); }
+      }
+      GSYNC();
+      { PHASE_IDS();
       { GemmArgs g{}; g.A = hn; g.lda = DM; g.Bt = Win; g.ldb = DM; g.K = DM; g.outb = pbuf; g.ldo = INC;
-        for (int rp = 0; rp < REP_GEMM; ++rp) for (int it = bid; it < 64 * 54; it += nb) gemm_tile<EPI_PROJ>(g, it / 54, it % 54, smem); }
-      GSYNC();
+        for (int rp = 0; rp < REP_GEMM; ++rp) for (int it = vb; it < 64 * 27; it += nb) { int mt_, nt_; tile_map(it, 27, mt_, nt_); gemm_tile<EPI_PROJ>(g, mt_, nt_, smem); } }
+      }
+      GSYNC();
+      { PHASE_IDS();
       {
         const int nqk = TCH * 10 / 8, ntr = 256 * 18;
-        for (int it = bid; it < nqk + ntr; it += nb) {
+        for (int it = bid2; it < nqk + ntr; it += nb2) {
           if (it < nqk) { qk_prep_item(P, layer, pbuf, L, it); continue; }
           const int t = it - nqk; const int tt = t / 18, cc = t % 18;
-          if (cc < 2) transpose_item(P, layer, pbuf, L, 0, cc, tt, vtg, smem);
-          else if (cc < 10) transpose_item(P, layer, pbuf, L, 1, cc - 2, tt, vtd, smem);
-          else transpose_item(P, layer, pbuf, L, 2, cc - 10, tt, zT, smem);
-        }
-      }
-      GSYNC();
+          if (cc < 2) transpose_item(P, layer, pbuf, L, 0, cc, tt, vtg, smg);
+          else if (cc < 10) transpose_item(P, layer, pbuf, L, 1, cc - 2, tt, vtd, smg);
+          else transpose_item(P, layer, pbuf, L, 2, cc - 10, tt, zT, smg);
+        }
+      }
+      }
+      GSYNC();
+      { PHASE_IDS();
       {
         const int nqt = L / 128;
         const int ndiff = nseq * 8 * nqt, ngqa = nseq * 8 * nqt, nhy = 512;
         const int nrep = (REP_ATTN > REP_HY) ? REP_ATTN : REP_HY;
-        for (int rp = 0; rp < nrep; ++rp) for (int it = bid; it < ndiff + ngqa + nhy; it += nb) {
+        for (int rp = 0; rp < nrep; ++rp) for (int it = bid2; it < ndiff + ngqa + nhy; it += nb2) {
           if (it < ndiff + ngqa ? (rp >= REP_ATTN) : (rp >= REP_HY)) continue;
           if (it < ndiff) {
             const int qt = it % nqt; const int hc = (it / nqt) & 7; const int seq = it / (nqt * 8);
@@ -792,7 +814,7 @@
             const size_t tb = (size_t)seq * L;
             attn_tile<128, true>(pbuf + tb * INC + OFF_DQ + hc * 64, pbuf + tb * INC + OFF_DK + hc * 64,
                                  vtd + ((size_t)seq * 512 + hh * 128) * L, L,
-                                 dO + tb * 1024 + (hh * 2 + cc) * 128, 1024, qt * 128, misc + 64 + hh * 257, smem);
+                                 dO + tb * 1024 + (hh * 2 + cc) * 128, 1024, qt * 128, misc + 64 + hh * 257, smg);
           } else if (it < ndiff + ngqa) {
             const int t = it - ndiff;
             const int qt = t % nqt; const int hd = (t / nqt) & 7; const int seq = t / (nqt * 8);
@@ -800,45 +822,61 @@
             const size_t tb = (size_t)seq * L;
             attn_tile<64, false>(pbuf + tb * INC + OFF_GQ + hd * 64, pbuf + tb * INC + OFF_GK + kvh * 64,
                                  vtg + ((size_t)seq * 128 + kvh * 64) * L, L,
-                                 ygq + tb * 512 + hd * 64, 512, qt * 128, nullptr, smem);
+                                 ygq + tb * 512 + hd * 64, 512, qt * 128, nullptr, smg);
           } else {
-            hyena_item(it - ndiff - ngqa, filt, zT, yT, nseq, L, smem);
+            hyena_item(it - ndiff - ngqa, filt, zT, yT, nseq, L, smg);
           }
         }
       }
-      GSYNC();
+      }
+      GSYNC();
+      { PHASE_IDS();
       {
         const int ndp = TCH * 4 / 8, nhp = 256 * 8;
-        for (int rp = 0; rp < REP_SMALL; ++rp) for (int it = bid; it < ndp + nhp; it += nb) {
+        for (int rp = 0; rp < REP_SMALL; ++rp) for (int it = bid2; it < ndp + nhp; it += nb2) {
           if (it < ndp) diff_post_item(P, layer, lam, lam_init, dO, ydf, it);
-          else { const int t = it - ndp; hyena_post_item(P, layer, pbuf, L, yT, zT, t % 8, t / 8, yhy, smem); }
-        }
-      }
-      GSYNC();
+          else { const int t = it - ndp; hyena_post_item(P, layer, pbuf, L, yT, zT, t % 8, t / 8, yhy, smg); }
+        }
+      }
+      }
+      GSYNC();
+      { PHASE_IDS();
       {
-        for (int rp = 0; rp < REP_GEMM; ++rp) for (int it = bid; it < 64 * 8; it += nb) {
+        for (int rp = 0; rp < REP_GEMM; ++rp) for (int it = vb; it < 64 * 4; it += nb) {
+          int mt_, nt_; tile_map(it, 4, mt_, nt_);
           for (int br = 0; br < 3; ++br) {
             GemmArgs g{}; g.A = (br == 0) ? yhy : (br == 1 ? ygq : ydf); g.lda = 512; g.Bt = Wbr + (size_t)br * 1024 * 512; g.ldb = 512; g.K = 512;
             g.gate = pbuf; g.macc = macc; g.outb = merged; g.br = br;
-            gemm_tile<EPI_MERGE>(g, it / 8, it % 8, smem);
+            gemm_tile<EPI_MERGE>(g, mt_, nt_, smem);
           }
         }
       }
-      GSYNC();
+      }
+      GSYNC();
+      { PHASE_IDS();
       { GemmArgs g{}; g.A = merged; g.lda = DM; g.Bt = Wout; g.ldb = DM; g.K = DM; g.xin = xres; g.xout = xres; g.scale = 1.0f;
-        for (int rp = 0; rp < REP_GEMM; ++rp) { if (rp > 0) { g.xin = xres; g.scale = 0.f; } for (int it = bid; it < 64 * 8; it += nb) gemm_tile<EPI_RESID>(g, it / 8, it % 8, smem); } }
-      GSYNC();
-      for (int rp = 0; rp < REP_SMALL; ++rp) for (int it = bid; it < TCH / 4; it += nb) { const int row = it * 4 + w; norm_row_bf16(xres + (size_t)row * DM, P.ffn2_norm + layer * DM, hn + (size_t)row * DM, lane); }
-      GSYNC();
+        for (int rp = 0; rp < REP_GEMM; ++rp) { if (rp > 0) { g.xin = xres; g.scale = 0.f; } for (int it = vb; it < 64 * 4; it += nb) { int mt_, nt_; tile_map(it, 4, mt_, nt_); gemm_tile<EPI_RESID>(g, mt_, nt_, smem); } } }
+      }
+      GSYNC();
+      { PHASE_IDS();
+      for (int rp = 0; rp < REP_SMALL; ++rp) for (int it = bid2; it < TCH / 4; it += nb2) { const int row = it * 4 + w; norm_row_bf16(xres + (size_t)row * DM, P.ffn2_norm + layer * DM, hn + (size_t)row * DM, lane); }
+      }
+      GSYNC();
+      { PHASE_IDS();
       { GemmArgs g{}; g.A = hn; g.lda = DM; g.Bt = Wf2in; g.ldb = DM; g.K = DM; g.outb = hid; g.ldo = DFF;
-        for (int rp = 0; rp < REP_GEMM; ++rp) for (int it = bid; it < 64 * 44; it += nb) gemm_tile<EPI_SWIGLU>(g, it / 44, it % 44, smem); }
-      GSYNC();
+        for (int rp = 0; rp < REP_GEMM; ++rp) for (int it = vb; it < 64 * 22; it += nb) { int mt_, nt_; tile_map(it, 22, mt_, nt_); gemm_tile<EPI_SWIGLU>(g, mt_, nt_, smem); } }
+      }
+      GSYNC();
+      { PHASE_IDS();
       { GemmArgs g{}; g.A = hid; g.lda = DFF; g.Bt = Wf2out; g.ldb = DFF; g.K = DFF; g.xin = xres; g.xout = xres; g.scale = 0.5f;
-        for (int rp = 0; rp < REP_GEMM; ++rp) { if (rp > 0) { g.xin = xres; g.scale = 0.f; } for (int it = bid; it < 64 * 8; it += nb) gemm_tile<EPI_RESID>(g, it / 8, it % 8, smem); } }
-      GSYNC();
-    }
-  }
-  for (int it = bid; it < NTOK / 4; it += nb) { const int row = it * 4 + w; norm_row_f32_inplace(P.out + (size_t)row * DM, P.final_norm, lane); }
+        for (int rp = 0; rp < REP_GEMM; ++rp) { if (rp > 0) { g.xin = xres; g.scale = 0.f; } for (int it = vb; it < 64 * 4; it += nb) { int mt_, nt_; tile_map(it, 4, mt_, nt_); gemm_tile<EPI_RESID>(g, mt_, nt_, smem); } } }
+      }
+      GSYNC();
+    }
+  }
+  { PHASE_IDS();
+  for (int it = bid2; it < NTOK / 4; it += nb2) { const int row = it * 4 + w; norm_row_f32_inplace(P.out + (size_t)row * DM, P.final_norm, lane); }
+  }
 }
 
 extern "C" void kernel_launch(void* const* d_in, const int* in_sizes, int n_in, void* d_out, int out_size, void* d_ws, size_t ws_size,
@@ -848,9 +886,9 @@
     int dev = 0, cus = 0, per_cu = 0;
     (void)hipGetDevice(&dev);
     (void)hipDeviceGetAttribute(&cus, hipDeviceAttributeMultiprocessorCount, dev);
-    (void)hipOccupancyMaxActiveBlocksPerMultiprocessor(&per_cu, fwd_megakernel, 256, 0);
+    (void)hipOccupancyMaxActiveBlocksPerMultiprocessor(&per_cu, fwd_megakernel, 512, 0);
     if (per_cu < 1) per_cu = 1;
-    if (per_cu > 2) per_cu = 2;
+    if (per_cu > 1) per_cu = 1;
     grid_blocks = cus * per_cu;
   }
   Params p{};
@@ -862,6 +900,6 @@
   p.out = (float*)d_out; p.ws = (char*)d_ws;
   void* args[] = {&p};
   (void)hipMemsetAsync((char*)d_ws + O_BAR, 0, XCD_BAR_WORDS * 4, stream);
-  hipError_t e = hipLaunchCooperativeKernel((void*)fwd_megakernel, dim3(grid_blocks), dim3(256), args, 0, stream);
+  hipError_t e = hipLaunchCooperativeKernel((void*)fwd_megakernel, dim3(grid_blocks), dim3(512), args, 0, stream);
   if (e != hipSuccess) fprintf(stderr, "cooperative launch failed: %s (grid %d)\n", hipGetErrorString(e), grid_blocks);
 }
```

Measured after the change: 23.71 ms. 4.3% less time.
